# Performance work log

Measured on AMD Instinct MI355X. Metric: run time of the kernel, lower is better.

## Reference

```python
"""Hybrid streaming encoder trunk (Hymba-style parallel head groups, DeepNorm post-LN), one inference step.

Each of DEPTH layers:
  z = x @ w_in  (one combined projection, columns partitioned among three head groups)
  group A: gated linear attention (GLA, 4 heads, dk=64, dv=128, low-rank rank-16 forget gate, per-token recurrence, blocked by CHUNK)
  group B: stick-breaking attention (4 heads x 64, strictly causal, no softmax, no positional encoding, 128-query blocks)
  group C: short gated convolution (256 channels): B * causal_depthwise_conv3(C * h)
  mix = concat(A, B, C) @ w_out
  x = LN(alpha * x + mix);  x = LN(alpha * x + relu(x @ w_up)^2 @ w_down)
An input LayerNorm (ln_in) normalises the trunk input so every group reads a normalised stream.

Inputs:
  x_prompt   (BATCH, SEQ, D_MODEL)            first SEQ frames of BATCH new streams (positions 0..SEQ-1)
  x_sample   (DEC_BATCH, DEC_SEQ, D_MODEL)    next frames of DEC_BATCH running streams (positions PAST_LEN..)
  cache_sb_k (DEPTH, DEC_BATCH, PAST_LEN, SB_HEADS, SB_DH)  stick-breaking keys of the cached frames
  cache_sb_v (DEPTH, DEC_BATCH, PAST_LEN, SB_HEADS, SB_DH)  stick-breaking values of the cached frames
  state_gla  (DEPTH, DEC_BATCH, GLA_HEADS, GLA_DK, GLA_DV)  GLA recurrent matrix state
  state_conv (DEPTH, DEC_BATCH, CONV_W-1, CONV_CH)          last (CONV_W-1) conv input rows
  weights (stacked over DEPTH where per-layer)

Returns the tuple
  (y_prompt      (BATCH, SEQ, D_MODEL),
   y_sample      (DEC_BATCH, DEC_SEQ, D_MODEL),
   new_sb_k_p    (DEPTH, BATCH, SEQ, SB_HEADS, SB_DH),
   new_sb_v_p    (DEPTH, BATCH, SEQ, SB_HEADS, SB_DH),
   gla_state_p   (DEPTH, BATCH, GLA_HEADS, GLA_DK, GLA_DV),
   conv_state_p  (DEPTH, BATCH, CONV_W-1, CONV_CH),
   new_sb_k_s    (DEPTH, DEC_BATCH, DEC_SEQ, SB_HEADS, SB_DH),
   new_sb_v_s    (DEPTH, DEC_BATCH, DEC_SEQ, SB_HEADS, SB_DH),
   gla_state_s   (DEPTH, DEC_BATCH, GLA_HEADS, GLA_DK, GLA_DV),
   conv_state_s  (DEPTH, DEC_BATCH, CONV_W-1, CONV_CH))
"""
import jax, jax.numpy as jnp
from jax import lax

D_MODEL = 1024
BATCH = 2
SEQ = 16384
DEPTH = 2
DEC_BATCH = 8
DEC_SEQ = 64
PAST_LEN = 4096

CHUNK = 64
GLA_HEADS = 4
GLA_DK = 64
GLA_DV = 128
GLA_GATE_RANK = 16
GLA_TAU = 16.0
GLA_W = GLA_HEADS * GLA_DV
GLA_KW = GLA_HEADS * GLA_DK
SB_HEADS = 4
SB_DH = 64
SB_W = SB_HEADS * SB_DH
SB_QBLOCK = 128
SB_KBLOCK = 128
CONV_CH = 256
CONV_W = 3
MIX_W = GLA_W + SB_W + CONV_CH
D_FF = 4 * D_MODEL
LN_EPS = 1e-5
DEEPNORM_ALPHA = (2 * DEPTH) ** 0.25
DEEPNORM_BETA = (8 * DEPTH) ** -0.25
SPLITS = (GLA_KW, GLA_KW, GLA_W, GLA_W, GLA_GATE_RANK, SB_W, SB_W, SB_W, CONV_CH, CONV_CH, CONV_CH)
N_IN = GLA_KW * 2 + GLA_W * 2 + GLA_GATE_RANK + SB_W * 3 + CONV_CH * 3


def layer_norm(x, g, b):
    xf = x.astype(jnp.float32)
    mu = xf.mean(-1, keepdims=True)
    var = jnp.square(xf - mu).mean(-1, keepdims=True)
    return ((xf - mu) * lax.rsqrt(var + LN_EPS) * g + b).astype(x.dtype)


def split_cols(z):
    outs, idx = [], 0
    for n in SPLITS:
        outs.append(z[..., idx:idx + n])
        idx += n
    return outs


def gla_chunk(S, q, k, v, lg):
    C = q.shape[2]
    b = jnp.cumsum(lg, axis=2)
    causal = jnp.tril(jnp.ones((C, C), dtype=bool))
    diff = b[:, :, :, None, :] - b[:, :, None, :, :]
    decay = jnp.exp(jnp.where(causal[None, None, :, :, None], diff, -jnp.inf))
    att = jnp.einsum('bhtk,bhsk,bhtsk->bhts', q, k, decay)
    o = (jnp.einsum('bhtk,bhkv->bhtv', q * jnp.exp(b), S)
         + jnp.einsum('bhts,bhsv->bhtv', att, v))
    b_last = b[:, :, -1:, :]
    S_new = (jnp.exp(b_last[:, :, 0, :])[..., None] * S
             + jnp.einsum('bhsk,bhsv->bhkv', k * jnp.exp(b_last - b), v))
    return S_new, o


def gla_seq(S0, q, k, v, lg):
    B, T = q.shape[0], q.shape[1]
    C = min(CHUNK, T)
    n = T // C

    def to_blocks(a):
        return a.reshape(B, n, C, a.shape[2], a.shape[3]).transpose(1, 0, 3, 2, 4)

    S_fin, o = lax.scan(lambda S, xs: gla_chunk(S, *xs), S0,
                        (to_blocks(q), to_blocks(k), to_blocks(v), to_blocks(lg)))
    o = o.transpose(1, 0, 3, 2, 4).reshape(B, T, GLA_HEADS, GLA_DV)
    return S_fin, o


def sb_block(q, q_pos, k, v):
    B, Qb, K = q.shape[0], q.shape[1], k.shape[1]
    nb = K // SB_KBLOCK
    k_pos = jnp.arange(K, dtype=jnp.int32)
    z = jnp.einsum('bqhd,bkhd->bhqk', q, k).astype(jnp.float32) * (SB_DH ** -0.5)
    mask = k_pos[None, :] < q_pos[:, None]
    lk = jnp.where(mask, jax.nn.log_sigmoid(-z), 0.0)
    lkb = lk.reshape(B, SB_HEADS, Qb, nb, SB_KBLOCK)
    later = (jnp.arange(SB_KBLOCK)[:, None] > jnp.arange(SB_KBLOCK)[None, :]).astype(jnp.float32)
    after_in = jnp.einsum('bhqnj,js->bhqns', lkb, later, precision=lax.Precision.HIGHEST)
    bsum = lkb.sum(-1)
    suff = bsum.sum(-1, keepdims=True) - jnp.cumsum(bsum, axis=-1)
    after = (after_in + suff[..., None]).reshape(B, SB_HEADS, Qb, K)
    A = jnp.exp(jnp.where(mask, jax.nn.log_sigmoid(z) + after, -jnp.inf))
    return jnp.einsum('bhqk,bkhd->bqhd', A.astype(v.dtype), v)


def sb_attention(q, k, v, past_len):
    B, T = q.shape[0], q.shape[1]
    Qb = min(SB_QBLOCK, T)
    n = T // Qb
    outs = []
    for i in range(n):
        q_pos = past_len + i * Qb + jnp.arange(Qb, dtype=jnp.int32)
        kend = past_len + (i + 1) * Qb
        kpad = -(-kend // SB_KBLOCK) * SB_KBLOCK
        kk, vv = k[:, :kend], v[:, :kend]
        if kpad > kend:
            padw = ((0, 0), (0, kpad - kend), (0, 0), (0, 0))
            kk, vv = jnp.pad(kk, padw), jnp.pad(vv, padw)
        outs.append(sb_block(q[:, i * Qb:(i + 1) * Qb], q_pos, kk, vv))
    return jnp.concatenate(outs, axis=1).reshape(B, T, SB_W)


def short_conv(u, prev, w):
    T = u.shape[1]
    up = jnp.concatenate([prev.astype(u.dtype), u], axis=1)
    y = w[CONV_W - 1] * up[:, CONV_W - 1:CONV_W - 1 + T]
    for i in range(CONV_W - 1):
        y = y + w[i] * up[:, i:i + T]
    return y, up[:, -(CONV_W - 1):]


def token_mixer(x, w_in, w_gate_up, b_gate, gla_norm_g, conv_w, w_out,
                past_k, past_v, S0, conv_prev, past_len):
    B, T, _ = x.shape
    f32 = jnp.float32
    gq, gk, gv, gr, glow, sq, sk, sv, cb, cc, ch = split_cols(x @ w_in)

    def heads(a, h):
        return a.reshape(B, T, h, -1)

    lg = jax.nn.log_sigmoid((glow @ w_gate_up + b_gate).astype(f32)) / GLA_TAU
    S_fin, go = gla_seq(S0.astype(f32),
                        heads(gq, GLA_HEADS).astype(f32) * (GLA_DK ** -0.5),
                        heads(gk, GLA_HEADS).astype(f32),
                        heads(gv, GLA_HEADS).astype(f32),
                        heads(lg, GLA_HEADS))
    go = go * lax.rsqrt(jnp.mean(go * go, axis=-1, keepdims=True) + LN_EPS)
    go = go.reshape(B, T, GLA_W).astype(x.dtype) * gla_norm_g * jax.nn.silu(gr)

    k_new, v_new = heads(sk, SB_HEADS), heads(sv, SB_HEADS)
    if past_k is None:
        k_all, v_all = k_new, v_new
    else:
        k_all = jnp.concatenate([past_k.astype(k_new.dtype), k_new], axis=1)
        v_all = jnp.concatenate([past_v.astype(v_new.dtype), v_new], axis=1)
    so = sb_attention(heads(sq, SB_HEADS), k_all, v_all, past_len)

    cy, conv_state = short_conv(cc * ch, conv_prev, conv_w)
    co = cb * cy

    out = jnp.concatenate([go, so, co], axis=-1) @ w_out
    return out, k_new, v_new, S_fin.astype(x.dtype), conv_state


def setup_inputs(seed: int = 0) -> dict:
    key = jax.random.key(seed)
    ks = jax.random.split(key, 24)

    def nrm(k, shape, s=1.0):
        return jax.random.normal(k, shape, jnp.float32) * s

    return {
        "x_prompt": nrm(ks[0], (BATCH, SEQ, D_MODEL)),
        "x_sample": nrm(ks[1], (DEC_BATCH, DEC_SEQ, D_MODEL)),
        "cache_sb_k": nrm(ks[2], (DEPTH, DEC_BATCH, PAST_LEN, SB_HEADS, SB_DH)),
        "cache_sb_v": nrm(ks[3], (DEPTH, DEC_BATCH, PAST_LEN, SB_HEADS, SB_DH)),
        "state_gla": nrm(ks[4], (DEPTH, DEC_BATCH, GLA_HEADS, GLA_DK, GLA_DV), 2.0),
        "state_conv": nrm(ks[5], (DEPTH, DEC_BATCH, CONV_W - 1, CONV_CH)),
        "ln_in_g": 1.0 + nrm(ks[6], (D_MODEL,), 0.02),
        "ln_in_b": nrm(ks[7], (D_MODEL,), 0.02),
        "w_in": nrm(ks[8], (DEPTH, D_MODEL, N_IN), D_MODEL ** -0.5),
        "w_gate_up": nrm(ks[9], (DEPTH, GLA_GATE_RANK, GLA_KW), GLA_GATE_RANK ** -0.5),
        "b_gate": nrm(ks[10], (DEPTH, GLA_KW), 0.02),
        "gla_norm_g": 1.0 + nrm(ks[11], (DEPTH, GLA_W), 0.02),
        "conv_w": nrm(ks[12], (DEPTH, CONV_W, CONV_CH), CONV_W ** -0.5),
        "w_out": nrm(ks[13], (DEPTH, MIX_W, D_MODEL), MIX_W ** -0.5 * DEEPNORM_BETA),
        "ln1_g": 1.0 + nrm(ks[14], (DEPTH, D_MODEL), 0.02),
        "ln1_b": nrm(ks[15], (DEPTH, D_MODEL), 0.02),
        "w_up": nrm(ks[16], (DEPTH, D_MODEL, D_FF), D_MODEL ** -0.5),
        "w_down": nrm(ks[17], (DEPTH, D_FF, D_MODEL), D_FF ** -0.5 * DEEPNORM_BETA),
        "ln2_g": 1.0 + nrm(ks[18], (DEPTH, D_MODEL), 0.02),
        "ln2_b": nrm(ks[19], (DEPTH, D_MODEL), 0.02),
    }


def reference(x_prompt, x_sample, cache_sb_k, cache_sb_v, state_gla, state_conv,
              ln_in_g, ln_in_b, w_in, w_gate_up, b_gate, gla_norm_g, conv_w, w_out,
              ln1_g, ln1_b, w_up, w_down, ln2_g, ln2_b):

    def trunk(x, c_k, c_v, s_gla, s_conv):
        B = x.shape[0]
        past_len = 0 if c_k is None else c_k.shape[2]
        x = layer_norm(x, ln_in_g, ln_in_b)
        ks_, vs_, gs_, cs_ = [], [], [], []
        for l in range(DEPTH):
            if c_k is None:
                pk, pv = None, None
                S0 = jnp.zeros((B, GLA_HEADS, GLA_DK, GLA_DV), jnp.float32)
                cprev = jnp.zeros((B, CONV_W - 1, CONV_CH), x.dtype)
            else:
                pk, pv, S0, cprev = c_k[l], c_v[l], s_gla[l], s_conv[l]
            mix, kn, vn, Sf, cst = token_mixer(x, w_in[l], w_gate_up[l], b_gate[l], gla_norm_g[l],
                                               conv_w[l], w_out[l], pk, pv, S0, cprev, past_len)
            x = layer_norm(DEEPNORM_ALPHA * x + mix, ln1_g[l], ln1_b[l])
            ff = jnp.square(jax.nn.relu(x @ w_up[l])) @ w_down[l]
            x = layer_norm(DEEPNORM_ALPHA * x + ff, ln2_g[l], ln2_b[l])
            ks_.append(kn); vs_.append(vn); gs_.append(Sf); cs_.append(cst)
        return x, jnp.stack(ks_), jnp.stack(vs_), jnp.stack(gs_), jnp.stack(cs_)

    y_prompt, k_p, v_p, gla_p, conv_p = trunk(x_prompt, None, None, None, None)
    y_sample, k_s, v_s, gla_s, conv_s = trunk(x_sample, cache_sb_k, cache_sb_v, state_gla, state_conv)
    return (y_prompt, y_sample, k_p, v_p, gla_p, conv_p, k_s, v_s, gla_s, conv_s)
```

## Files before the change

kernel.hip:

```cpp
#include <hip/hip_runtime.h>
#include <hip/hip_cooperative_groups.h>
#include <cstdio>
#include <cstdint>
namespace cg = cooperative_groups;
namespace pg8 {
#define PG8_LAS __attribute__((address_space(3)))
typedef unsigned short bf16_t;
typedef short bf16x8 __attribute__((ext_vector_type(8)));
typedef float f32x4 __attribute__((ext_vector_type(4)));
typedef unsigned u32x4 __attribute__((ext_vector_type(4)));
constexpr int BM = 256, BK = 64, HALF = 128, HTB = HALF * BK * 2  , STAGE_BYTES = 8 * HTB, NXCD = 8, WGM = 8;

__host__ __device__ __forceinline__ int lds_byte(int r, int c) { const int st = (r >> 4) * 2 + (c >> 5), rr = r & 15, cc = c & 31, ob = rr * 64 + cc * 2; return st * 1024 + (ob ^ (((ob >> 9) & 1) << 5)); }
__host__ __device__ __forceinline__ void stage_rc(int b, int& R, int& C) { const int st = b / 1024, sb = b % 1024, swz = sb ^ (((sb >> 9) & 1) << 5); R = (st >> 1) * 16 + swz / 64; C = (st & 1) * 32 + (swz % 64) / 2; }
__host__ __device__ __forceinline__ int perm32(int rho) { const int n = rho >> 4, i = rho & 15; return 8 * (i >> 2) + 4 * n + (i & 3); }

struct Unit { int pm, pn; };
struct Gemm { const bf16_t* A; const bf16_t* Bt; int M, N, K; };

struct StaticOrder {
    int nM, nN, nwg, G, c;
    __host__ __device__ void init(int M, int N, int G_, int c_) { nM = M / BM; nN = N / BM; nwg = nM * nN; G = G_; c = c_; }
    __host__ __device__ bool next(int i, Unit& u) const {
        const long L = (long)i * G + c; if (L >= nwg) return false;
        int wgid = (int)L; { const int q = nwg / NXCD, r = nwg % NXCD, xcd = wgid % NXCD, off = wgid / NXCD; wgid = (xcd < r ? xcd * (q + 1) : r * (q + 1) + (xcd - r) * q) + off; }
        const int nig = WGM * nN, gid = wgid / nig, fm = gid * WGM, gsz = (nM - fm) < WGM ? (nM - fm) : WGM;
        u.pm = fm + ((wgid % nig) % gsz); u.pn = (wgid % nig) / gsz; return true;
    }
    __device__ __forceinline__ void a_ready(const Unit&) const {}
    __device__ __forceinline__ void done(const Unit&) const {}
};

__device__ __forceinline__ unsigned cvt_pk_bf16(float lo, float hi) { unsigned r; asm volatile("v_cvt_pk_bf16_f32 %0, %1, %2" : "=v"(r) : "v"(lo), "v"(hi)); return r; }
typedef unsigned u32x4 __attribute__((ext_vector_type(4)));
__device__ __forceinline__ float bf_lo(unsigned w) { return __builtin_bit_cast(float, w << 16); }
__device__ __forceinline__ float bf_hi(unsigned w) { return __builtin_bit_cast(float, w & 0xffff0000u); }

struct EpiZ {
    static constexpr bool PERM = true, AFTER_DRAIN = false;
    bf16_t* Zp; float* out; int l;
    __device__ __forceinline__ void operator()(const f32x4 (&acc)[2][2][4][2], const Unit& u, int wr, int wc, int fr, int fq) const {
        constexpr int ldz = 3328; constexpr size_t O_KP = 34078720, O_VP = 50855936, O_KS = 67766272, O_VS = 68028416;
        const int row0 = u.pm * BM + wr * 64 + fr, colt = wc * 32 + 8 * fq, col0 = u.pn * BM + colt;
        const bool smp = u.pm >= 128; const bool kvt = (u.pn == 7) || (u.pn == 8);
        const size_t fbase = smp ? ((u.pn == 7 ? O_KS : O_VS) + (size_t)l * 131072) : ((u.pn == 7 ? O_KP : O_VP) + (size_t)l * 8388608);
        float* fo = out + fbase + (size_t)(row0 - (smp ? 32768 : 0)) * 256 + colt;
#pragma unroll
        for (int ai = 0; ai < 2; ++ai)
#pragma unroll
            for (int m = 0; m < 4; ++m) { const int ro = ai * HALF + m * 16; bf16_t* rowp = Zp + (size_t)(row0 + ro) * ldz + col0;
#pragma unroll
                for (int bj = 0; bj < 2; ++bj) { const f32x4 v0 = acc[ai][bj][m][0], v1 = acc[ai][bj][m][1];
                    u32x4 w; w.x = cvt_pk_bf16(v0[0], v0[1]); w.y = cvt_pk_bf16(v0[2], v0[3]); w.z = cvt_pk_bf16(v1[0], v1[1]); w.w = cvt_pk_bf16(v1[2], v1[3]);
                    *(u32x4*)(rowp + bj * HALF) = w;
                    if (kvt) { float* p = fo + (size_t)ro * 256 + bj * HALF; *(f32x4*)p = v0; *(f32x4*)(p + 4) = v1; } }
                asm volatile("" ::: "memory"); }
    }
};
struct EpiT {
    static constexpr bool PERM = true, AFTER_DRAIN = false;
    const bf16_t* X; float* T;
    __device__ __forceinline__ void operator()(const f32x4 (&acc)[2][2][4][2], const Unit& u, int wr, int wc, int fr, int fq) const {
        constexpr float alpha = 1.41421356237309515f;
        const int row0 = u.pm * BM + wr * 64 + fr, col0 = u.pn * BM + wc * 32 + 8 * fq;
#pragma unroll
        for (int ai = 0; ai < 2; ++ai)
#pragma unroll
            for (int m = 0; m < 4; ++m) { const size_t off = (size_t)(row0 + ai * HALF + m * 16) * 1024 + col0;
#pragma unroll
                for (int bj = 0; bj < 2; ++bj) { const u32x4 xw = *(const u32x4*)(X + off + bj * HALF);
                    f32x4 v0 = acc[ai][bj][m][0], v1 = acc[ai][bj][m][1];
                    v0[0] += alpha * bf_lo(xw.x); v0[1] += alpha * bf_hi(xw.x); v0[2] += alpha * bf_lo(xw.y); v0[3] += alpha * bf_hi(xw.y);
                    v1[0] += alpha * bf_lo(xw.z); v1[1] += alpha * bf_hi(xw.z); v1[2] += alpha * bf_lo(xw.w); v1[3] += alpha * bf_hi(xw.w);
                    float* p = T + off + bj * HALF; *(f32x4*)p = v0; *(f32x4*)(p + 4) = v1; }
                asm volatile("" ::: "memory"); }
    }
};
struct EpiH {
    static constexpr bool PERM = true, AFTER_DRAIN = false;
    bf16_t* Hp;
    __device__ __forceinline__ void operator()(const f32x4 (&acc)[2][2][4][2], const Unit& u, int wr, int wc, int fr, int fq) const {
        constexpr int ldh = 4096; const int row0 = u.pm * BM + wr * 64 + fr, col0 = u.pn * BM + wc * 32 + 8 * fq;
#pragma unroll
        for (int ai = 0; ai < 2; ++ai)
#pragma unroll
            for (int m = 0; m < 4; ++m) { bf16_t* rowp = Hp + (size_t)(row0 + ai * HALF + m * 16) * ldh + col0;
#pragma unroll
                for (int bj = 0; bj < 2; ++bj) { f32x4 v0 = acc[ai][bj][m][0], v1 = acc[ai][bj][m][1];
#pragma unroll
                    for (int e = 0; e < 4; ++e) { const float a = v0[e] > 0.f ? v0[e] : 0.f, b = v1[e] > 0.f ? v1[e] : 0.f; v0[e] = a * a; v1[e] = b * b; }
                    u32x4 w; w.x = cvt_pk_bf16(v0[0], v0[1]); w.y = cvt_pk_bf16(v0[2], v0[3]); w.z = cvt_pk_bf16(v1[0], v1[1]); w.w = cvt_pk_bf16(v1[2], v1[3]);
                    *(u32x4*)(rowp + bj * HALF) = w; }
                asm volatile("" ::: "memory"); }
    }
};
template <class Epi, class Sched, bool ALIGN_EPI = false, bool SP2 = false>
__device__ __forceinline__ void gemm_phase(PG8_LAS unsigned char* lds, const Gemm g, const Sched& S, const Epi& E) {
    int tid_ = threadIdx.x; asm volatile("" : "+v"(tid_));
    const int tid = tid_, wid = __builtin_amdgcn_readfirstlane(tid >> 6), lane = tid & 63, wr = wid >> 2, wc = wid & 3, fr = lane & 15, fq = lane >> 4;
    const int K = g.K, nt = K / BK;
    unsigned voffA[2], voffB[2];
#pragma unroll
    for (int i = 0; i < 2; ++i) { int R, C; stage_rc(tid * 16 + i * 8192, R, C); const int Rb = Epi::PERM ? ((R & ~31) + perm32(R & 31)) : R;
        voffA[i] = (unsigned)(R * K + C) * 2u; voffB[i] = (unsigned)(Rb * K + C) * 2u; }
    const size_t kstep = (size_t)(BK * 2);
    const size_t hstep = (size_t)HALF * K * 2;
    const size_t tstep = 2 * hstep;
    const unsigned ldsw = (unsigned)wid * 1024u;
    const int aoff = lds_byte(wr * 64 + fr, fq * 8), boff = lds_byte(wc * 32 + fr, fq * 8);
#define PG8_SA(b, h) (((b) * 2 + (h)) * HTB)
#define PG8_SB(b, h) ((4 + (b) * 2 + (h)) * HTB)
#define PG8_STAGE(bufoff, gbase, voff) do { _Pragma("unroll") for (int _i = 0; _i < 2; ++_i) \
        __builtin_amdgcn_global_load_lds((const unsigned*)((const char*)(gbase) + (voff)[_i]), (PG8_LAS unsigned*)(lds + (bufoff) + ldsw + _i * 8192), 16, 0, 0); } while (0)
#define PG8_LDA(dst, b, h) do { _Pragma("unroll") for (int m = 0; m < 4; ++m) _Pragma("unroll") for (int k = 0; k < 2; ++k) dst[m][k] = *(const PG8_LAS bf16x8*)(lds + PG8_SA(b, h) + aoff + m * 2048 + k * 1024); } while (0)
#define PG8_LDB(dst, b, h) do { _Pragma("unroll") for (int n = 0; n < 2; ++n) _Pragma("unroll") for (int k = 0; k < 2; ++k) dst[n][k] = *(const PG8_LAS bf16x8*)(lds + PG8_SB(b, h) + boff + n * 2048 + k * 1024); } while (0)
#define PG8_MMA(ai, bj, At, Bt) do { __builtin_amdgcn_s_setprio(1); _Pragma("unroll") for (int m = 0; m < 4; ++m) _Pragma("unroll") for (int n = 0; n < 2; ++n) _Pragma("unroll") for (int k = 0; k < 2; ++k) \
        acc[ai][bj][m][n] = __builtin_amdgcn_mfma_f32_16x16x32_bf16(Bt[n][k], At[m][k], acc[ai][bj][m][n], 0, 0, 0); __builtin_amdgcn_s_setprio(0); } while (0)
#define PG8_WAIT_V(n) asm volatile("s_waitcnt vmcnt(" #n ")" ::: "memory")
#define PG8_WAIT_L(n) asm volatile("s_waitcnt lgkmcnt(" #n ")" ::: "memory")
#define PG8_BAR __builtin_amdgcn_s_barrier()
#define PG8_SCHED __builtin_amdgcn_sched_barrier(0)
    Unit cur, nxt; int ui = 0;
    if (!S.next(0, cur)) return;
    f32x4 acc[2][2][4][2];
#pragma unroll
    for (int a = 0; a < 2; ++a)
#pragma unroll
        for (int b = 0; b < 2; ++b)
#pragma unroll
            for (int m = 0; m < 4; ++m)
#pragma unroll
                for (int n = 0; n < 2; ++n) acc[a][b][m][n] = (f32x4){0.f, 0.f, 0.f, 0.f};
    bf16x8 At[4][2], B0[2][2], B1[2][2];
    const char* cA = (const char*)g.A + (size_t)cur.pm * tstep; const char* cB = (const char*)g.Bt + (size_t)cur.pn * tstep;
    S.a_ready(cur);
    if constexpr (SP2) {
        PG8_STAGE(PG8_SB(0, 0), cB, voffB); PG8_STAGE(PG8_SB(0, 1), cB + hstep, voffB); PG8_STAGE(PG8_SA(0, 0), cA, voffA); PG8_STAGE(PG8_SA(0, 1), cA + hstep, voffA);
        if (wr == 1) PG8_BAR;
        PG8_WAIT_V(2); PG8_BAR;
        PG8_STAGE(PG8_SB(1, 0), cB + kstep, voffB); PG8_STAGE(PG8_SA(1, 0), cA + kstep, voffA); PG8_STAGE(PG8_SB(1, 1), cB + hstep + kstep, voffB);
        PG8_WAIT_V(6); PG8_BAR;
    } else {
        PG8_STAGE(PG8_SB(0, 0), cB, voffB); PG8_STAGE(PG8_SA(0, 0), cA, voffA); PG8_STAGE(PG8_SB(0, 1), cB + hstep, voffB); PG8_STAGE(PG8_SA(0, 1), cA + hstep, voffA);
        if (wr == 1) PG8_BAR;
        PG8_WAIT_V(4); PG8_BAR;
        PG8_STAGE(PG8_SB(1, 0), cB + kstep, voffB); PG8_STAGE(PG8_SA(1, 0), cA + kstep, voffA); PG8_STAGE(PG8_SB(1, 1), cB + hstep + kstep, voffB);
        PG8_WAIT_V(6); PG8_BAR;
    }
    for (;;) {
        const bool has_next = S.next(ui + 1, nxt);
        const char* nA = has_next ? (const char*)g.A + (size_t)nxt.pm * tstep : cA; const char* nB = has_next ? (const char*)g.Bt + (size_t)nxt.pn * tstep : cB;
        for (int t = 0; t < nt; t += 2) {
            const bool last = (t == nt - 2);
            const char* a1 = cA + (size_t)(t + 1) * kstep;
            const char* a2 = last ? nA : cA + (size_t)(t + 2) * kstep; const char* b2 = last ? nB : cB + (size_t)(t + 2) * kstep;
            const char* a3 = a2 + kstep; const char* b3 = b2 + kstep;
            if (last && has_next) S.a_ready(nxt);
            if constexpr (SP2) {
            PG8_LDB(B0, 0, 0); PG8_LDB(B1, 0, 1); PG8_SCHED; PG8_LDA(At, 0, 0); PG8_STAGE(PG8_SA(1, 1), a1 + hstep, voffA);
            PG8_WAIT_V(8); PG8_WAIT_L(0); PG8_BAR; PG8_MMA(0, 0, At, B0); PG8_MMA(0, 1, At, B1); PG8_BAR; PG8_SCHED;
            PG8_LDA(At, 0, 1); PG8_STAGE(PG8_SB(0, 0), b2, voffB); PG8_STAGE(PG8_SB(0, 1), b2 + hstep, voffB); PG8_STAGE(PG8_SA(0, 0), a2, voffA);
            PG8_WAIT_V(8); PG8_WAIT_L(0); PG8_BAR; PG8_MMA(1, 0, At, B0); PG8_MMA(1, 1, At, B1); PG8_BAR; PG8_SCHED;
            PG8_LDB(B0, 1, 0); PG8_LDB(B1, 1, 1); PG8_SCHED; PG8_LDA(At, 1, 0); PG8_STAGE(PG8_SA(0, 1), a2 + hstep, voffA);
            PG8_WAIT_V(8); PG8_WAIT_L(0); PG8_BAR; PG8_MMA(0, 0, At, B0); PG8_MMA(0, 1, At, B1); PG8_BAR; PG8_SCHED;
            PG8_LDA(At, 1, 1); PG8_STAGE(PG8_SB(1, 0), b3, voffB); PG8_STAGE(PG8_SB(1, 1), b3 + hstep, voffB); PG8_STAGE(PG8_SA(1, 0), a3, voffA);
            PG8_WAIT_V(8); PG8_WAIT_L(0); PG8_BAR; PG8_MMA(1, 0, At, B0); PG8_MMA(1, 1, At, B1); PG8_BAR; PG8_SCHED;
            } else {
            PG8_LDB(B0, 0, 0); PG8_SCHED; PG8_LDA(At, 0, 0); PG8_STAGE(PG8_SA(1, 1), a1 + hstep, voffA);
            PG8_WAIT_L(8); PG8_BAR; PG8_WAIT_L(0); PG8_MMA(0, 0, At, B0); PG8_BAR; PG8_SCHED;
            PG8_LDB(B1, 0, 1); PG8_STAGE(PG8_SB(0, 0), b2, voffB);
            PG8_BAR; PG8_WAIT_L(0); PG8_MMA(0, 1, At, B1); PG8_BAR;
            PG8_LDA(At, 0, 1); PG8_STAGE(PG8_SA(0, 0), a2, voffA);
            PG8_BAR; PG8_WAIT_L(0); PG8_MMA(1, 0, At, B0); PG8_BAR; PG8_SCHED;
            PG8_STAGE(PG8_SB(0, 1), b2 + hstep, voffB);
            PG8_WAIT_V(6); PG8_BAR; PG8_MMA(1, 1, At, B1); PG8_BAR;
            PG8_LDB(B0, 1, 0); PG8_SCHED; PG8_LDA(At, 1, 0); PG8_STAGE(PG8_SA(0, 1), a2 + hstep, voffA);
            PG8_WAIT_L(8); PG8_BAR; PG8_WAIT_L(0); PG8_MMA(0, 0, At, B0); PG8_BAR; PG8_SCHED;
            PG8_LDB(B1, 1, 1); PG8_STAGE(PG8_SB(1, 0), b3, voffB);
            PG8_BAR; PG8_WAIT_L(0); PG8_MMA(0, 1, At, B1); PG8_BAR;
            PG8_LDA(At, 1, 1); PG8_STAGE(PG8_SA(1, 0), a3, voffA);
            PG8_BAR; PG8_WAIT_L(0); PG8_MMA(1, 0, At, B0); PG8_BAR; PG8_SCHED;
            PG8_STAGE(PG8_SB(1, 1), b3 + hstep, voffB);
            PG8_WAIT_V(6); PG8_BAR; PG8_MMA(1, 1, At, B1); PG8_BAR;
            }
        }
        if constexpr (ALIGN_EPI) { if (wr == 0) PG8_BAR; }
        if constexpr (!Epi::AFTER_DRAIN) { E(acc, cur, wr, wc, fr, fq); S.done(cur); }
        if (!has_next) break;
#pragma unroll
        for (int a = 0; a < 2; ++a)
#pragma unroll
            for (int b = 0; b < 2; ++b)
#pragma unroll
                for (int m = 0; m < 4; ++m)
#pragma unroll
                    for (int n = 0; n < 2; ++n) acc[a][b][m][n] = (f32x4){0.f, 0.f, 0.f, 0.f};
        cur = nxt; cA = nA; cB = nB; ++ui;
        if constexpr (ALIGN_EPI) { if (wr == 1) PG8_BAR; }
    }
    PG8_WAIT_V(0);
    if constexpr (!ALIGN_EPI) { if (wr == 0) PG8_BAR; }
    PG8_BAR;
    if constexpr (Epi::AFTER_DRAIN) { E.fused(acc, cur, wr, wc, fr, fq, lds, wid, lane); S.done(cur); }
#undef PG8_SA
#undef PG8_SB
#undef PG8_STAGE
#undef PG8_LDA
#undef PG8_LDB
#undef PG8_MMA
#undef PG8_WAIT_V
#undef PG8_WAIT_L
#undef PG8_BAR
#undef PG8_SCHED
}
}

constexpr int DM = 1024, NB_P = 2, SEQ = 16384, DEPTH = 2, NB_S = 8, SEQ_S = 64, PAST = 4096, FF = 4096;
constexpr int MP = NB_P * SEQ, MS = NB_S * SEQ_S, MT = MP + MS;
constexpr int NIN = 3088, NZ = 3328;
constexpr int ZQ = 0, ZK = 256, ZV = 512, ZR = 1024, ZSQ = 1536, ZSK = 1792, ZSV = 2048, ZCB = 2304, ZCC = 2560, ZCH = 2816, ZGLOW = 3072;
constexpr float LN_EPS = 1e-5f;
constexpr float ALPHA = 1.41421356237309515f;
constexpr int NWAVES = 8, NTHR = 512;
constexpr size_t O_Y = 0, O_KP = 34078720, O_VP = 50855936, O_GP = 67633152, O_CP = 67764224, O_KS = 67766272, O_VS = 68028416, O_GS = 68290560, O_CS = 68814848, O_END = 68823040;
constexpr size_t MiB = 1u << 20;
constexpr size_t WS_W = 1 * MiB;
constexpr size_t W_LAYER = (size_t)NZ * DM * 2 + (size_t)DM * DM * 2 + (size_t)FF * DM * 2 * 2;
constexpr size_t WOFF_OUT = (size_t)NZ * DM * 2, WOFF_UP = WOFF_OUT + (size_t)DM * DM * 2, WOFF_DOWN = WOFF_UP + (size_t)FF * DM * 2;
constexpr size_t WS_X = 50 * MiB;
constexpr size_t WS_Z = 115 * MiB;
constexpr size_t WS_MIX = WS_Z + (size_t)MT * NZ * 2;
constexpr size_t WS_H = WS_Z;
constexpr size_t WS_U = 392 * MiB;
constexpr int NGT = 8 * 256 + 32;
constexpr size_t WS_S = WS_U + (size_t)NGT * 8192 * 4;
constexpr size_t WS_D = WS_S + (size_t)NGT * 8192 * 2;
constexpr size_t WS_END = WS_D + (size_t)NGT * 64 * 4;
static_assert(WS_W + 2 * W_LAYER <= WS_X && WS_X + (size_t)MT * DM * 2 <= WS_Z && WS_MIX + (size_t)MT * DM * 2 <= WS_U && WS_H + (size_t)MT * FF * 2 <= WS_U && WS_END <= 512 * MiB, "ws map");
constexpr int LDS_BYTES = 147456;

#define LAS __attribute__((address_space(3)))
typedef unsigned short bf16;
typedef float f32x4 __attribute__((ext_vector_type(4)));
typedef short bf16x8 __attribute__((ext_vector_type(8)));
typedef short bf16x4 __attribute__((ext_vector_type(4)));
typedef unsigned u32x4 __attribute__((ext_vector_type(4)));
typedef unsigned u32x2 __attribute__((ext_vector_type(2)));
using pg8::cvt_pk_bf16; using pg8::bf_lo; using pg8::bf_hi;
__device__ __forceinline__ bf16 f2bf(float f) { return (bf16)(cvt_pk_bf16(f, 0.f) & 0xffffu); }
__device__ __forceinline__ float bf2f(bf16 b) { return __builtin_bit_cast(float, (unsigned)b << 16); }
constexpr float LOG2E = 1.4426950408889634f, LN2 = 0.6931471805599453f;
__device__ __forceinline__ float fexp(float x) { return __builtin_amdgcn_exp2f(x * LOG2E); }
__device__ __forceinline__ float softplus(float z) { const float e = __builtin_amdgcn_exp2f(-__builtin_fabsf(z) * LOG2E); return __builtin_fmaxf(z, 0.f) + LN2 * __builtin_amdgcn_logf(1.f + e); }
__device__ __forceinline__ f32x4 mfma16(bf16x8 a, bf16x8 b, f32x4 c) { return __builtin_amdgcn_mfma_f32_16x16x32_bf16(a, b, c, 0, 0, 0); }
__device__ __forceinline__ int otid() { int t = threadIdx.x; asm volatile("" : "+v"(t)); return t; }
__device__ __forceinline__ float wave_sum(float v) {
#pragma unroll
    for (int o = 1; o < 64; o <<= 1) v += __shfl_xor(v, o);
    return v;
}

struct Args {
    const float* xp; const float* xs; const float* ck; const float* cv; const float* sg; const float* sc;
    const float* ln_in_g; const float* ln_in_b; const float* w_in; const float* w_gate_up; const float* b_gate; const float* gla_norm_g; const float* conv_w; const float* w_out;
    const float* ln1_g; const float* ln1_b; const float* w_up; const float* w_down; const float* ln2_g; const float* ln2_b;
    float* out; unsigned char* ws;
};
typedef const __attribute__((address_space(4))) Args* CArgs;
__device__ __forceinline__ CArgs get_args() { CArgs p = (CArgs)__builtin_amdgcn_kernarg_segment_ptr(); asm volatile("" : "+s"(p)); return p; }

__device__ __forceinline__ void p0_transpose_item(const float* W, int ldw, int K, bf16* WT, int n0, int src0, int nvalid, int k0, LAS float* scr, int lane) {
    const int c = lane & 31; const bool ok = c < nvalid;
#pragma unroll 8
    for (int i = 0; i < 32; ++i) { const int kk = 2 * i + (lane >> 5); scr[kk * 33 + c] = ok ? W[(size_t)(k0 + kk) * ldw + src0 + c] : 0.f; }
    asm volatile("s_waitcnt lgkmcnt(0)" ::: "memory");
    const int c8 = lane & 7;
#pragma unroll
    for (int j = 0; j < 4; ++j) { const int n = (lane >> 3) + 8 * j; const LAS float* s = scr + (8 * c8) * 33 + n;
        u32x4 o; o.x = cvt_pk_bf16(s[0 * 33], s[1 * 33]); o.y = cvt_pk_bf16(s[2 * 33], s[3 * 33]); o.z = cvt_pk_bf16(s[4 * 33], s[5 * 33]); o.w = cvt_pk_bf16(s[6 * 33], s[7 * 33]);
        *(u32x4*)(WT + (size_t)(n0 + n) * K + k0 + 8 * c8) = o; }
    asm volatile("s_waitcnt lgkmcnt(0)" ::: "memory");
}
__device__ __forceinline__ void ln_row(const float* xrow, const float* g, const float* b, bf16* outb, float* outf, int lane) {
    const f32x4* xr = (const f32x4*)xrow + lane;
    f32x4 v[4]; float s = 0.f;
#pragma unroll
    for (int j = 0; j < 4; ++j) { v[j] = xr[64 * j]; s += (v[j].x + v[j].y) + (v[j].z + v[j].w); }
    const float mean = wave_sum(s) * (1.f / DM); float s2 = 0.f;
#pragma unroll
    for (int j = 0; j < 4; ++j) { v[j] = v[j] - mean; s2 += (v[j].x * v[j].x + v[j].y * v[j].y) + (v[j].z * v[j].z + v[j].w * v[j].w); }
    const float rstd = 1.f / sqrtf(wave_sum(s2) * (1.f / DM) + LN_EPS);
#pragma unroll
    for (int j = 0; j < 4; ++j) { const f32x4 gg = ((const f32x4*)g)[lane + 64 * j], bb = ((const f32x4*)b)[lane + 64 * j]; const f32x4 o = v[j] * rstd * gg + bb;
        if (outb) { u32x2 w; w.x = cvt_pk_bf16(o.x, o.y); w.y = cvt_pk_bf16(o.z, o.w); ((u32x2*)outb)[lane + 64 * j] = w; }
        if (outf) ((f32x4*)outf)[lane + 64 * j] = o; }
}

__device__ __forceinline__ void p0_prologue(CArgs A, LAS unsigned char* lds, int gw, int ngw, int wave, int lane) {
    LAS float* scr = (LAS float*)(lds + wave * 16384);
    constexpr int I_IN = 16 * (NZ / 32), I_OUT = 16 * 32, I_UP = 16 * (FF / 32), I_DOWN = (FF / 64) * 32, I_L = I_IN + I_OUT + I_UP + I_DOWN;
    for (int it = gw; it < 2 * I_L; it += ngw) {
        const int l = it / I_L; int r = it % I_L; unsigned char* wb = A->ws + WS_W + (size_t)l * W_LAYER;
        if (r < I_IN) { const int nblk = NZ / 32, kb = r / nblk, nb = r % nblk, n0 = 32 * nb; int src0, nv;
            if (n0 < 1536) { src0 = n0; nv = 32; } else if (n0 < 3072) { src0 = n0 + 16; nv = 32; } else if (n0 == 3072) { src0 = 1536; nv = 16; } else { src0 = 0; nv = 0; }
            p0_transpose_item(A->w_in + (size_t)l * DM * NIN, NIN, DM, (bf16*)wb, n0, src0, nv, 64 * kb, scr, lane); continue; }
        r -= I_IN;
        if (r < I_OUT) { const int kb = r / 32, nb = r % 32; p0_transpose_item(A->w_out + (size_t)l * DM * DM, DM, DM, (bf16*)(wb + WOFF_OUT), 32 * nb, 32 * nb, 32, 64 * kb, scr, lane); continue; }
        r -= I_OUT;
        if (r < I_UP) { const int kb = r / 128, nb = r % 128; p0_transpose_item(A->w_up + (size_t)l * DM * FF, FF, DM, (bf16*)(wb + WOFF_UP), 32 * nb, 32 * nb, 32, 64 * kb, scr, lane); continue; }
        r -= I_UP;
        { const int kb = r / 32, nb = r % 32; p0_transpose_item(A->w_down + (size_t)l * FF * DM, DM, FF, (bf16*)(wb + WOFF_DOWN), 32 * nb, 32 * nb, 32, 64 * kb, scr, lane); }
    }
    bf16* X = (bf16*)(A->ws + WS_X);
    for (int m = gw; m < MT; m += ngw) { const float* src = (m < MP) ? A->xp + (size_t)m * DM : A->xs + (size_t)(m - MP) * DM; ln_row(src, A->ln_in_g, A->ln_in_b, X + (size_t)m * DM, nullptr, lane); }
}

constexpr int SB_KS = 72, SB_VS = 136;
constexpr int SB_OFF_K = 0, SB_OFF_V = 128 * SB_KS * 2, SB_OFF_F = SB_OFF_V + 64 * SB_VS * 2;
__device__ __forceinline__ bf16x8 cvt8(const float* p) { const f32x4 a = *(const f32x4*)p, b = *(const f32x4*)(p + 4); u32x4 w; w.x = cvt_pk_bf16(a.x, a.y); w.y = cvt_pk_bf16(a.z, a.w); w.z = cvt_pk_bf16(b.x, b.y); w.w = cvt_pk_bf16(b.z, b.w); return __builtin_bit_cast(bf16x8, w); }
__device__ __forceinline__ void sb_attn_unit(LAS unsigned char* lds, const bf16* Z, const float* cacheK, const float* cacheV, bf16* MIX, int sample, int b, int h, int qb) {
    const int tid = otid(), lane = tid & 63, wave = __builtin_amdgcn_readfirstlane(tid >> 6), r = lane & 15, quad = lane >> 4;
    LAS bf16* Ks = (LAS bf16*)(lds + SB_OFF_K); LAS bf16* Vt = (LAS bf16*)(lds + SB_OFF_V); volatile LAS unsigned* flags = (volatile LAS unsigned*)(lds + SB_OFF_F);
    const int nq = sample ? 64 : 128;
    const size_t rowbase = sample ? (size_t)(MP + b * 64) : (size_t)b * SEQ + (size_t)qb * 128;
    const int qpos0 = sample ? PAST : qb * 128, kb_diag = sample ? 32 : qb;
    const bool wactive = wave * 16 < nq;
    bf16x8 qf[2];
    { const bf16* qp = Z + (rowbase + (wactive ? wave * 16 + r : 0)) * NZ + ZSQ + h * 64 + quad * 8; qf[0] = *(const bf16x8*)qp; qf[1] = *(const bf16x8*)(qp + 32); }
    const int tq = qpos0 + wave * 16 + r;
    float carry = 0.f;
    f32x4 oacc[4];
#pragma unroll
    for (int i = 0; i < 4; ++i) oacc[i] = (f32x4){0.f, 0.f, 0.f, 0.f};
    for (int kb = kb_diag; kb >= 0; --kb) {
#pragma unroll
        for (int i = 0; i < 2; ++i) {
            const int ch = tid + i * 512, key = ch >> 3, c8 = (ch & 7) * 8;
            bf16x8 kv, vv;
            if (!sample) { const bf16* p = Z + ((size_t)b * SEQ + (size_t)kb * 128 + key) * NZ + h * 64 + c8; kv = *(const bf16x8*)(p + ZSK); vv = *(const bf16x8*)(p + ZSV); }
            else if (kb < 32) { const size_t o = (((size_t)b * PAST + (size_t)kb * 128 + key) * 4 + h) * 64 + c8; kv = cvt8(cacheK + o); vv = cvt8(cacheV + o); }
            else if (key < 64) { const bf16* p = Z + ((size_t)MP + b * 64 + key) * NZ + h * 64 + c8; kv = *(const bf16x8*)(p + ZSK); vv = *(const bf16x8*)(p + ZSV); }
            else { kv = (bf16x8){0, 0, 0, 0, 0, 0, 0, 0}; vv = kv; }
            *(LAS bf16x8*)(Ks + key * SB_KS + c8) = kv;
#pragma unroll
            for (int e = 0; e < 8; ++e) Vt[(c8 + e) * SB_VS + key] = (bf16)vv[e];
        }
        __syncthreads();
        bool done = true;
        if (wactive) {
            f32x4 z[8], xl[8];
#pragma unroll
            for (int kt = 0; kt < 8; ++kt) { z[kt] = (f32x4){0.f, 0.f, 0.f, 0.f};
#pragma unroll
                for (int ks = 0; ks < 2; ++ks) { const bf16x8 a = *(const LAS bf16x8*)(Ks + (16 * kt + r) * SB_KS + ks * 32 + quad * 8); z[kt] = mfma16(a, qf[ks], z[kt]); } }
            const bool diag = (kb == kb_diag);
            float G[8], T[8];
#pragma unroll
            for (int kt = 0; kt < 8; ++kt) {
                float g = 0.f;
#pragma unroll
                for (int j = 0; j < 4; ++j) { const float zz = z[kt][j] * 0.125f; const int kabs = kb * 128 + 16 * kt + 4 * quad + j; const bool valid = !diag || (kabs < tq);
                    const float sp = softplus(zz); xl[kt][j] = valid ? -sp : 0.f; z[kt][j] = valid ? (zz - sp) : -1e30f; g += xl[kt][j]; }
                const float b_ = __shfl_xor(g, 16), c_ = __shfl_xor(g, 32), d_ = __shfl_xor(g, 48);
                T[kt] = (g + b_) + (c_ + d_);
                G[kt] = quad == 0 ? (b_ + c_ + d_) : quad == 1 ? (c_ + d_) : quad == 2 ? b_ : 0.f;
            }
            float after = carry; unsigned pk[8][2];
#pragma unroll
            for (int kt = 7; kt >= 0; --kt) {
                const float a3 = after + G[kt], a2 = a3 + xl[kt][3], a1 = a2 + xl[kt][2], a0 = a1 + xl[kt][1];
                const float p0 = fexp(z[kt][0] + a0), p1 = fexp(z[kt][1] + a1), p2 = fexp(z[kt][2] + a2), p3 = fexp(z[kt][3] + a3);
                pk[kt][0] = cvt_pk_bf16(p0, p1); pk[kt][1] = cvt_pk_bf16(p2, p3);
                after += T[kt];
            }
            carry = after;
#pragma unroll
            for (int i = 0; i < 4; ++i) {
                u32x4 pw; pw.x = pk[2 * i][0]; pw.y = pk[2 * i][1]; pw.z = pk[2 * i + 1][0]; pw.w = pk[2 * i + 1][1];
                const bf16x8 pb = __builtin_bit_cast(bf16x8, pw);
#pragma unroll
                for (int dt = 0; dt < 4; ++dt) {
                    const LAS bf16* vp = Vt + (16 * dt + r) * SB_VS + 32 * i + 4 * quad;
                    const u32x2 lo = *(const LAS u32x2*)vp, hi = *(const LAS u32x2*)(vp + 16);
                    u32x4 vw; vw.x = lo.x; vw.y = lo.y; vw.z = hi.x; vw.w = hi.y;
                    oacc[dt] = mfma16(__builtin_bit_cast(bf16x8, vw), pb, oacc[dt]);
                }
            }
            done = __all(carry < -104.f);
        }
        if (lane == 0) flags[wave] = done ? 1u : 0u;
        __syncthreads();
        unsigned alld = 1u;
#pragma unroll
        for (int w = 0; w < 8; ++w) alld &= flags[w];
        if (alld) break;
    }
    if (wactive) {
        bf16* op = MIX + (rowbase + wave * 16 + r) * DM + 512 + h * 64 + 4 * quad;
#pragma unroll
        for (int dt = 0; dt < 4; ++dt) { u32x2 w; w.x = cvt_pk_bf16(oacc[dt][0], oacc[dt][1]); w.y = cvt_pk_bf16(oacc[dt][2], oacc[dt][3]); *(u32x2*)(op + 16 * dt) = w; }
    }
    __syncthreads();
}

constexpr int GS = 72;
constexpr int G_OFF_B = 0, G_OFF_PART = 16384, G_OFF_QS = 18432, G_OFF_KS = 27648, G_OFF_KLT = 36864, G_OFF_VT = 46080, G_OFF_ATT = 64512, G_OFF_ST = 73728, G_OFF_WG = 92160, G_OFF_SSQ = 96256, G_OFF_GLW = 96768;
__device__ __forceinline__ void gla_unit(LAS unsigned char* lds, const int mode, const bf16* Z, const float* Wg, const float* bg, const float* gnorm, float* U, bf16* Sb, float* Dd, bf16* MIX, size_t rowbase, int h, int gt) {
    const int tid = otid(), lane = tid & 63, wave = __builtin_amdgcn_readfirstlane(tid >> 6), r = lane & 15, quad = lane >> 4;
    LAS float* bsm = (LAS float*)(lds + G_OFF_B); LAS float* part = (LAS float*)(lds + G_OFF_PART);
    LAS bf16* qs = (LAS bf16*)(lds + G_OFF_QS); LAS bf16* ks = (LAS bf16*)(lds + G_OFF_KS); LAS bf16* klT = (LAS bf16*)(lds + G_OFF_KLT);
    LAS bf16* Vt = (LAS bf16*)(lds + G_OFF_VT); LAS bf16* att = (LAS bf16*)(lds + G_OFF_ATT); LAS bf16* St = (LAS bf16*)(lds + G_OFF_ST);
    LAS float* wg = (LAS float*)(lds + G_OFF_WG); LAS float* ssq = (LAS float*)(lds + G_OFF_SSQ); LAS float* glw = (LAS float*)(lds + G_OFF_GLW);
#pragma unroll
    for (int i = 0; i < 2; ++i) { const int e = tid + i * 512; wg[e] = Wg[(e >> 6) * 256 + h * 64 + (e & 63)]; glw[e] = bf2f(Z[(rowbase + (e >> 4)) * NZ + ZGLOW + (e & 15)]); }
#pragma unroll
    for (int i = 0; i < 2; ++i) { const int ch = tid + i * 512, s = ch >> 4, c8 = (ch & 15) * 8; const bf16x8 vv = *(const bf16x8*)(Z + (rowbase + s) * NZ + ZV + h * 128 + c8);
#pragma unroll
        for (int e = 0; e < 8; ++e) Vt[(c8 + e) * GS + s] = (bf16)vv[e]; }
    if (mode == 1) {
#pragma unroll
        for (int i = 0; i < 2; ++i) { const int ch = tid + i * 512, v = ch >> 3, c8 = (ch & 7) * 8; *(LAS bf16x8*)(St + v * GS + c8) = *(const bf16x8*)(Sb + (size_t)gt * 8192 + v * 64 + c8); }
    }
    __syncthreads();
    { const int k = lane, seg = wave; float loc[8]; float run = 0.f; const float bias = bg[h * 64 + k];
#pragma unroll
        for (int tt = 0; tt < 8; ++tt) { const int t = seg * 8 + tt; float pre = bias;
#pragma unroll
            for (int i = 0; i < 16; ++i) pre += glw[t * 16 + i] * wg[i * 64 + k];
            const float lg = -softplus(-pre) * (1.f / 16.f); run += lg; loc[tt] = run; }
        part[seg * 64 + k] = run;
        __syncthreads();
        float pre = 0.f;
#pragma unroll
        for (int s2 = 0; s2 < 8; ++s2) pre += (s2 < seg) ? part[s2 * 64 + k] : 0.f;
#pragma unroll
        for (int tt = 0; tt < 8; ++tt) bsm[(seg * 8 + tt) * 64 + k] = pre + loc[tt];
    }
    __syncthreads();
    { const int t = tid >> 3, c8 = (tid & 7) * 8; const bf16* zp = Z + (rowbase + t) * NZ + h * 64 + c8;
        const bf16x8 k8 = *(const bf16x8*)(zp + ZK);
        if (mode == 1) { const bf16x8 q8 = *(const bf16x8*)(zp + ZQ); float qv[8], kv[8];
#pragma unroll
            for (int e = 0; e < 8; ++e) { const float bb = bsm[t * 64 + c8 + e]; qv[e] = bf2f((bf16)q8[e]) * 0.125f * fexp(bb); kv[e] = bf2f((bf16)k8[e]) * fexp(-bb); }
            u32x4 w; w.x = cvt_pk_bf16(qv[0], qv[1]); w.y = cvt_pk_bf16(qv[2], qv[3]); w.z = cvt_pk_bf16(qv[4], qv[5]); w.w = cvt_pk_bf16(qv[6], qv[7]); *(LAS u32x4*)(qs + t * GS + c8) = w;
            w.x = cvt_pk_bf16(kv[0], kv[1]); w.y = cvt_pk_bf16(kv[2], kv[3]); w.z = cvt_pk_bf16(kv[4], kv[5]); w.w = cvt_pk_bf16(kv[6], kv[7]); *(LAS u32x4*)(ks + t * GS + c8) = w;
        } else {
#pragma unroll
            for (int e = 0; e < 8; ++e) { const float bb = bsm[t * 64 + c8 + e], bl = bsm[63 * 64 + c8 + e]; klT[(c8 + e) * GS + t] = f2bf(bf2f((bf16)k8[e]) * fexp(bl - bb)); }
            if (tid < 64) Dd[(size_t)gt * 64 + tid] = fexp(bsm[63 * 64 + tid]);
        }
    }
    __syncthreads();
    if (mode == 0) {
#pragma unroll
        for (int nt = 0; nt < 4; ++nt) { f32x4 c = (f32x4){0.f, 0.f, 0.f, 0.f};
#pragma unroll
            for (int k0 = 0; k0 < 2; ++k0) { const bf16x8 a = *(const LAS bf16x8*)(Vt + (16 * wave + r) * GS + k0 * 32 + quad * 8), bq = *(const LAS bf16x8*)(klT + (16 * nt + r) * GS + k0 * 32 + quad * 8); c = mfma16(a, bq, c); }
#pragma unroll
            for (int j = 0; j < 4; ++j) U[(size_t)gt * 8192 + (16 * wave + 4 * quad + j) * 64 + 16 * nt + r] = c[j]; }
    } else {
        { const int mt = wave >> 1;
#pragma unroll
            for (int n2 = 0; n2 < 2; ++n2) { const int nt = (wave & 1) * 2 + n2; f32x4 c = (f32x4){0.f, 0.f, 0.f, 0.f};
#pragma unroll
                for (int k0 = 0; k0 < 2; ++k0) { const bf16x8 a = *(const LAS bf16x8*)(qs + (16 * mt + r) * GS + k0 * 32 + quad * 8), bq = *(const LAS bf16x8*)(ks + (16 * nt + r) * GS + k0 * 32 + quad * 8); c = mfma16(a, bq, c); }
#pragma unroll
                for (int j = 0; j < 4; ++j) { const int t = 16 * mt + 4 * quad + j, s = 16 * nt + r; att[t * GS + s] = f2bf(s <= t ? c[j] : 0.f); } } }
        __syncthreads();
        const int mt = wave >> 1; f32x4 o[4]; float sq[4] = {0.f, 0.f, 0.f, 0.f};
#pragma unroll
        for (int n4 = 0; n4 < 4; ++n4) { const int nt = (wave & 1) * 4 + n4; f32x4 c = (f32x4){0.f, 0.f, 0.f, 0.f};
#pragma unroll
            for (int k0 = 0; k0 < 2; ++k0) { const bf16x8 a = *(const LAS bf16x8*)(att + (16 * mt + r) * GS + k0 * 32 + quad * 8), bq = *(const LAS bf16x8*)(Vt + (16 * nt + r) * GS + k0 * 32 + quad * 8); c = mfma16(a, bq, c); }
#pragma unroll
            for (int k0 = 0; k0 < 2; ++k0) { const bf16x8 a = *(const LAS bf16x8*)(qs + (16 * mt + r) * GS + k0 * 32 + quad * 8), bq = *(const LAS bf16x8*)(St + (16 * nt + r) * GS + k0 * 32 + quad * 8); c = mfma16(a, bq, c); }
            o[n4] = c;
#pragma unroll
            for (int j = 0; j < 4; ++j) sq[j] += c[j] * c[j]; }
#pragma unroll
        for (int j = 0; j < 4; ++j) { float v = sq[j]; v += __shfl_xor(v, 1); v += __shfl_xor(v, 2); v += __shfl_xor(v, 4); v += __shfl_xor(v, 8); sq[j] = v; }
        if (r == 0) {
#pragma unroll
            for (int j = 0; j < 4; ++j) ssq[(16 * mt + 4 * quad + j) * 2 + (wave & 1)] = sq[j]; }
        __syncthreads();
#pragma unroll
        for (int j = 0; j < 4; ++j) { const int t = 16 * mt + 4 * quad + j; const float rstd = 1.f / sqrtf((ssq[t * 2] + ssq[t * 2 + 1]) * (1.f / 128.f) + LN_EPS);
#pragma unroll
            for (int n4 = 0; n4 < 4; ++n4) { const int v = 16 * ((wave & 1) * 4 + n4) + r; const float gr = bf2f(Z[(rowbase + t) * NZ + ZR + h * 128 + v]);
                const float on = o[n4][j] * rstd;
                const float val = on * gnorm[h * 128 + v] * (gr / (1.f + fexp(-gr)));
                MIX[(rowbase + t) * DM + h * 128 + v] = f2bf(val); } }
    }
    __syncthreads();
}

__device__ __forceinline__ void gla_scan(CArgs A, int l, int gtid, int nthreads) {
    const float* U = (const float*)(A->ws + WS_U); bf16* Sb = (bf16*)(A->ws + WS_S); const float* Dd = (const float*)(A->ws + WS_D);
    for (int it = gtid; it < 65536 + 32 * 8192; it += nthreads) {
        if (it < 65536) { const int seq = it >> 13, e = it & 8191, k = e & 63, v = e >> 6; float S = 0.f;
#pragma unroll 8
            for (int c = 0; c < 256; ++c) { const size_t gt = (size_t)seq * 256 + c; Sb[gt * 8192 + e] = f2bf(S); S = Dd[gt * 64 + k] * S + U[gt * 8192 + e]; }
            A->out[O_GP + (size_t)l * 65536 + (size_t)seq * 8192 + k * 128 + v] = S;
        } else { const int p = it - 65536, sq = p >> 13, e = p & 8191, k = e & 63, v = e >> 6; const size_t gt = 2048 + sq;
            const float S0 = A->sg[(size_t)l * 262144 + (size_t)sq * 8192 + k * 128 + v];
            Sb[gt * 8192 + e] = f2bf(S0);
            A->out[O_GS + (size_t)l * 262144 + (size_t)sq * 8192 + k * 128 + v] = Dd[gt * 64 + k] * S0 + U[gt * 8192 + e]; }
    }
}

__device__ __forceinline__ void conv_phase(CArgs A, int l, int gtid, int nthreads) {
    const bf16* Z = (const bf16*)(A->ws + WS_Z); bf16* MIX = (bf16*)(A->ws + WS_MIX); const float* cw = A->conv_w + (size_t)l * 3 * 256;
    for (int it = gtid; it < MT * 32; it += nthreads) {
        const int row = it >> 5, c8 = (it & 31) * 8; int t, b, sample;
        if (row < MP) { sample = 0; b = row >> 14; t = row & (SEQ - 1); } else { sample = 1; b = (row - MP) >> 6; t = (row - MP) & 63; }
        const bf16* zp = Z + (size_t)row * NZ + c8;
        const u32x4 cb = *(const u32x4*)(zp + ZCB), cc0 = *(const u32x4*)(zp + ZCC), ch0 = *(const u32x4*)(zp + ZCH);
        float u0[8], u1[8], u2[8], cbf[8];
        { const unsigned* c = (const unsigned*)&cc0; const unsigned* hh = (const unsigned*)&ch0; const unsigned* bb = (const unsigned*)&cb;
#pragma unroll
          for (int e = 0; e < 4; ++e) { u0[2 * e] = bf_lo(c[e]) * bf_lo(hh[e]); u0[2 * e + 1] = bf_hi(c[e]) * bf_hi(hh[e]); cbf[2 * e] = bf_lo(bb[e]); cbf[2 * e + 1] = bf_hi(bb[e]); } }
#pragma unroll
        for (int d = 1; d <= 2; ++d) { float* ud = (d == 1) ? u1 : u2;
            if (t - d >= 0) { const bf16* zq = zp - (size_t)d * NZ; const u32x4 c1 = *(const u32x4*)(zq + ZCC), h1 = *(const u32x4*)(zq + ZCH); const unsigned* c = (const unsigned*)&c1; const unsigned* hh = (const unsigned*)&h1;
#pragma unroll
                for (int e = 0; e < 4; ++e) { ud[2 * e] = bf_lo(c[e]) * bf_lo(hh[e]); ud[2 * e + 1] = bf_hi(c[e]) * bf_hi(hh[e]); } }
            else if (sample) { const float* pv = A->sc + (((size_t)l * NB_S + b) * 2 + (2 + t - d)) * 256 + c8;
#pragma unroll
                for (int e = 0; e < 8; ++e) ud[e] = pv[e]; }
            else {
#pragma unroll
                for (int e = 0; e < 8; ++e) ud[e] = 0.f; } }
        float y[8];
#pragma unroll
        for (int e = 0; e < 8; ++e) y[e] = cbf[e] * (cw[512 + c8 + e] * u0[e] + cw[256 + c8 + e] * u1[e] + cw[c8 + e] * u2[e]);
        u32x4 w; w.x = cvt_pk_bf16(y[0], y[1]); w.y = cvt_pk_bf16(y[2], y[3]); w.z = cvt_pk_bf16(y[4], y[5]); w.w = cvt_pk_bf16(y[6], y[7]);
        *(u32x4*)(MIX + (size_t)row * DM + 768 + c8) = w;
        const int T = sample ? SEQ_S : SEQ;
        if (t >= T - 2) { float* o = sample ? A->out + O_CS + (((size_t)l * NB_S + b) * 2 + (t - (T - 2))) * 256 + c8 : A->out + O_CP + (((size_t)l * NB_P + b) * 2 + (t - (T - 2))) * 256 + c8;
#pragma unroll
            for (int e = 0; e < 8; ++e) o[e] = u0[e]; }
    }
}

__device__ __forceinline__ void phase_gemm_in(LAS unsigned char* lds, int l) {
    CArgs A = get_args(); const int G = gridDim.x, bx = blockIdx.x;
    pg8::Gemm g{(const bf16*)(A->ws + WS_X), (const bf16*)(A->ws + WS_W + (size_t)l * W_LAYER), MT, NZ, DM}; pg8::StaticOrder S; S.init(MT, NZ, G, bx);
    pg8::EpiZ E{(bf16*)(A->ws + WS_Z), A->out, l};
    pg8::gemm_phase<pg8::EpiZ, pg8::StaticOrder, true, true>(lds, g, S, E);
}
__device__ __forceinline__ void phase_gemm_out(LAS unsigned char* lds, int l) {
    CArgs A = get_args(); const int G = gridDim.x, bx = blockIdx.x;
    pg8::Gemm g{(const bf16*)(A->ws + WS_MIX), (const bf16*)(A->ws + WS_W + (size_t)l * W_LAYER + WOFF_OUT), MT, DM, DM}; pg8::StaticOrder S; S.init(MT, DM, G, bx);
    pg8::EpiT E{(const bf16*)(A->ws + WS_X), A->out + O_Y};
    pg8::gemm_phase<pg8::EpiT, pg8::StaticOrder, true, true>(lds, g, S, E);
}
__device__ __forceinline__ void phase_gemm_up(LAS unsigned char* lds, int l) {
    CArgs A = get_args(); const int G = gridDim.x, bx = blockIdx.x;
    pg8::Gemm g{(const bf16*)(A->ws + WS_X), (const bf16*)(A->ws + WS_W + (size_t)l * W_LAYER + WOFF_UP), MT, FF, DM}; pg8::StaticOrder S; S.init(MT, FF, G, bx);
    pg8::EpiH E{(bf16*)(A->ws + WS_H)};
    pg8::gemm_phase<pg8::EpiH, pg8::StaticOrder, true, true>(lds, g, S, E);
}
__device__ __forceinline__ void phase_gemm_down(LAS unsigned char* lds, int l) {
    CArgs A = get_args(); const int G = gridDim.x, bx = blockIdx.x;
    pg8::Gemm g{(const bf16*)(A->ws + WS_H), (const bf16*)(A->ws + WS_W + (size_t)l * W_LAYER + WOFF_DOWN), MT, DM, FF}; pg8::StaticOrder S; S.init(MT, DM, G, bx);
    pg8::EpiT E{(const bf16*)(A->ws + WS_X), A->out + O_Y};
    pg8::gemm_phase<pg8::EpiT, pg8::StaticOrder, true, true>(lds, g, S, E);
}
__device__ __forceinline__ void gt_rows(int gt, size_t& rowbase, int& h) {
    if (gt < 2048) { const int bh = gt >> 8, c = gt & 255; h = bh & 3; rowbase = (size_t)(bh >> 2) * SEQ + (size_t)c * 64; } else { const int s = gt - 2048; h = s & 3; rowbase = (size_t)MP + (size_t)(s >> 2) * 64; }
}
__device__ __forceinline__ void phase_mix_local(LAS unsigned char* lds, int l) {
    CArgs A = get_args(); const int G = gridDim.x, bx = blockIdx.x;
    const bf16* Z = (const bf16*)(A->ws + WS_Z); bf16* MIX = (bf16*)(A->ws + WS_MIX);
    const float* ck = A->ck + (size_t)l * NB_S * PAST * 256; const float* cv = A->cv + (size_t)l * NB_S * PAST * 256;
    constexpr int NSB = 1024 + 32;
    for (int u = bx; u < NSB; u += G) {
        if (u < 1024) { const int qb = 127 - (u >> 3), bh = u & 7; sb_attn_unit(lds, Z, ck, cv, MIX, 0, bh >> 2, bh & 3, qb); }
        else { const int s = u - 1024; sb_attn_unit(lds, Z, ck, cv, MIX, 1, s >> 2, s & 3, 0); }
    }
    const float* Wg = A->w_gate_up + (size_t)l * 16 * 256; const float* bg = A->b_gate + (size_t)l * 256; const float* gn = A->gla_norm_g + (size_t)l * 512;
    float* U = (float*)(A->ws + WS_U); bf16* Sb = (bf16*)(A->ws + WS_S); float* Dd = (float*)(A->ws + WS_D);
    for (int gt = bx; gt < NGT; gt += G) { size_t rowbase; int h; gt_rows(gt, rowbase, h); gla_unit(lds, 0, Z, Wg, bg, gn, U, Sb, Dd, MIX, rowbase, h, gt); }
    conv_phase(A, l, bx * NTHR + otid(), G * NTHR);
}
__device__ __forceinline__ void phase_gla_out(LAS unsigned char* lds, int l) {
    CArgs A = get_args(); const int G = gridDim.x, bx = blockIdx.x;
    const bf16* Z = (const bf16*)(A->ws + WS_Z); bf16* MIX = (bf16*)(A->ws + WS_MIX);
    const float* Wg = A->w_gate_up + (size_t)l * 16 * 256; const float* bg = A->b_gate + (size_t)l * 256; const float* gn = A->gla_norm_g + (size_t)l * 512;
    float* U = (float*)(A->ws + WS_U); bf16* Sb = (bf16*)(A->ws + WS_S); float* Dd = (float*)(A->ws + WS_D);
    for (int gt = bx; gt < NGT; gt += G) { size_t rowbase; int h; gt_rows(gt, rowbase, h); gla_unit(lds, 1, Z, Wg, bg, gn, U, Sb, Dd, MIX, rowbase, h, gt); }
}
__device__ __forceinline__ void phase_ln(int l, int which) {
    CArgs A = get_args(); const int tid = otid(); const int G = gridDim.x, bx = blockIdx.x, lane = tid & 63, wave = tid >> 6;
    const int gw = bx * NWAVES + wave, ngw = G * NWAVES;
    float* T = A->out + O_Y; bf16* X = (bf16*)(A->ws + WS_X);
    const float* g = (which ? A->ln2_g : A->ln1_g) + (size_t)l * DM; const float* b = (which ? A->ln2_b : A->ln1_b) + (size_t)l * DM;
    const bool last = which && (l == DEPTH - 1);
    for (int m = gw; m < MT; m += ngw) ln_row(T + (size_t)m * DM, g, b, last ? nullptr : X + (size_t)m * DM, last ? T + (size_t)m * DM : nullptr, lane);
}

__global__ void __launch_bounds__(NTHR, 2) hymba_fwd(Args Aunused) {
    extern __shared__ __attribute__((aligned(16))) unsigned char lds_raw[];
    LAS unsigned char* lds = (LAS unsigned char*)lds_raw;
    cg::grid_group grid = cg::this_grid();
    { CArgs A = get_args(); const int tid = otid(), wave = tid >> 6; p0_prologue(A, lds, blockIdx.x * NWAVES + wave, gridDim.x * NWAVES, wave, tid & 63); }
    grid.sync();
    for (int l = 0; l < DEPTH; ++l) {
#ifndef NO_GZ
        phase_gemm_in(lds, l);
#endif
        grid.sync();
#ifndef NO_MIXL
        phase_mix_local(lds, l);
#endif
        grid.sync();
        { CArgs A = get_args(); gla_scan(A, l, blockIdx.x * NTHR + otid(), gridDim.x * NTHR); }
        grid.sync();
#ifndef NO_GLAO
        phase_gla_out(lds, l);
#endif
        grid.sync();
#ifndef NO_GT
        phase_gemm_out(lds, l);
#endif
        grid.sync();
        phase_ln(l, 0);             grid.sync();
#ifndef NO_GH
        phase_gemm_up(lds, l);
#endif
        grid.sync();
#ifndef NO_GT
        phase_gemm_down(lds, l);
#endif
        grid.sync();
        phase_ln(l, 1);
        if (l + 1 < DEPTH) grid.sync();
    }
}

extern "C" void kernel_launch(void* const* d_in, const int* in_sizes, int n_in, void* d_out, int out_size, void* d_ws, size_t ws_size, hipStream_t stream) {
    static int grid = 0;
    if (grid == 0) {
        int dev = 0, cus = 0, per_cu = 0;
        hipGetDevice(&dev); hipDeviceGetAttribute(&cus, hipDeviceAttributeMultiprocessorCount, dev);
        hipFuncSetAttribute((const void*)hymba_fwd, hipFuncAttributeMaxDynamicSharedMemorySize, LDS_BYTES);
        if (hipOccupancyMaxActiveBlocksPerMultiprocessor(&per_cu, (const void*)hymba_fwd, NTHR, LDS_BYTES) != hipSuccess || per_cu < 1) { (void)hipGetLastError(); per_cu = 1; }
        grid = cus * per_cu;
        if (ws_size < WS_END || n_in != 20 || (size_t)out_size != O_END) fprintf(stderr, "kernel_launch: unexpected sizes ws %zu n_in %d out %d\n", ws_size, n_in, out_size);
    }
    Args a{};
    a.xp = (const float*)d_in[0]; a.xs = (const float*)d_in[1]; a.ck = (const float*)d_in[2]; a.cv = (const float*)d_in[3]; a.sg = (const float*)d_in[4]; a.sc = (const float*)d_in[5];
    a.ln_in_g = (const float*)d_in[6]; a.ln_in_b = (const float*)d_in[7]; a.w_in = (const float*)d_in[8]; a.w_gate_up = (const float*)d_in[9]; a.b_gate = (const float*)d_in[10];
    a.gla_norm_g = (const float*)d_in[11]; a.conv_w = (const float*)d_in[12]; a.w_out = (const float*)d_in[13]; a.ln1_g = (const float*)d_in[14]; a.ln1_b = (const float*)d_in[15];
    a.w_up = (const float*)d_in[16]; a.w_down = (const float*)d_in[17]; a.ln2_g = (const float*)d_in[18]; a.ln2_b = (const float*)d_in[19];
    a.out = (float*)d_out; a.ws = (unsigned char*)d_ws;
    void* args[] = {&a};
    hipError_t e = hipLaunchCooperativeKernel((const void*)hymba_fwd, dim3(grid), dim3(NTHR), args, LDS_BYTES, stream);
    if (e != hipSuccess) fprintf(stderr, "cooperative launch failed: %s (grid %d)\n", hipGetErrorString(e), grid);
}
```

Baseline: 3.393 ms.

## Replace grid syncs with XCD barrier, split small GEMMs, precompute GLA gate lowrank

Several independent changes. Cooperative grid.sync is replaced with a custom hierarchical per-XCD atomic barrier that has a spin timeout. The low-rank GLA gate projection is moved out of the input GEMM and into the LayerNorm pass, using weights staged in LDS, which narrows Z from 3328 to 3072 columns. The decode rows (512) now run through a separate small split-K MFMA GEMM instead of padding the big 256-row tiles. The GLA scan is rewritten with register prefetch and split across thread halves. These changes aim to cut barrier cost, wasted tile work on the small decode batch, and scan latency, at the cost of extra LN compute and a more fragile custom barrier.

```diff
diff --git a/kernel.hip b/kernel.hip
--- a/kernel.hip
+++ b/kernel.hip
@@ -40,7 +40,7 @@
     static constexpr bool PERM = true, AFTER_DRAIN = false;
     bf16_t* Zp; float* out; int l;
     __device__ __forceinline__ void operator()(const f32x4 (&acc)[2][2][4][2], const Unit& u, int wr, int wc, int fr, int fq) const {
-        constexpr int ldz = 3328; constexpr size_t O_KP = 34078720, O_VP = 50855936, O_KS = 67766272, O_VS = 68028416;
+        constexpr int ldz = 3072; constexpr size_t O_KP = 34078720, O_VP = 50855936, O_KS = 67766272, O_VS = 68028416;
         const int row0 = u.pm * BM + wr * 64 + fr, colt = wc * 32 + 8 * fq, col0 = u.pn * BM + colt;
         const bool smp = u.pm >= 128; const bool kvt = (u.pn == 7) || (u.pn == 8);
         const size_t fbase = smp ? ((u.pn == 7 ? O_KS : O_VS) + (size_t)l * 131072) : ((u.pn == 7 ? O_KP : O_VP) + (size_t)l * 8388608);
@@ -217,8 +217,8 @@
 
 constexpr int DM = 1024, NB_P = 2, SEQ = 16384, DEPTH = 2, NB_S = 8, SEQ_S = 64, PAST = 4096, FF = 4096;
 constexpr int MP = NB_P * SEQ, MS = NB_S * SEQ_S, MT = MP + MS;
-constexpr int NIN = 3088, NZ = 3328;
-constexpr int ZQ = 0, ZK = 256, ZV = 512, ZR = 1024, ZSQ = 1536, ZSK = 1792, ZSV = 2048, ZCB = 2304, ZCC = 2560, ZCH = 2816, ZGLOW = 3072;
+constexpr int NIN = 3088, NZ = 3072;
+constexpr int ZQ = 0, ZK = 256, ZV = 512, ZR = 1024, ZSQ = 1536, ZSK = 1792, ZSV = 2048, ZCB = 2304, ZCC = 2560, ZCH = 2816;
 constexpr float LN_EPS = 1e-5f;
 constexpr float ALPHA = 1.41421356237309515f;
 constexpr int NWAVES = 8, NTHR = 512;
@@ -235,7 +235,8 @@
 constexpr int NGT = 8 * 256 + 32;
 constexpr size_t WS_S = WS_U + (size_t)NGT * 8192 * 4;
 constexpr size_t WS_D = WS_S + (size_t)NGT * 8192 * 2;
-constexpr size_t WS_END = WS_D + (size_t)NGT * 64 * 4;
+constexpr size_t WS_GLOW = WS_D + (size_t)NGT * 64 * 4;
+constexpr size_t WS_END = WS_GLOW + (size_t)MT * 16 * 4;
 static_assert(WS_W + 2 * W_LAYER <= WS_X && WS_X + (size_t)MT * DM * 2 <= WS_Z && WS_MIX + (size_t)MT * DM * 2 <= WS_U && WS_H + (size_t)MT * FF * 2 <= WS_U && WS_END <= 512 * MiB, "ws map");
 constexpr int LDS_BYTES = 147456;
 
@@ -281,7 +282,7 @@
         *(u32x4*)(WT + (size_t)(n0 + n) * K + k0 + 8 * c8) = o; }
     asm volatile("s_waitcnt lgkmcnt(0)" ::: "memory");
 }
-__device__ __forceinline__ void ln_row(const float* xrow, const float* g, const float* b, bf16* outb, float* outf, int lane) {
+__device__ __forceinline__ void ln_row(const float* xrow, const float* g, const float* b, bf16* outb, float* outf, float* glow, const LAS float* Wl, int lane) {
     const f32x4* xr = (const f32x4*)xrow + lane;
     f32x4 v[4]; float s = 0.f;
 #pragma unroll
@@ -291,9 +292,26 @@
     for (int j = 0; j < 4; ++j) { v[j] = v[j] - mean; s2 += (v[j].x * v[j].x + v[j].y * v[j].y) + (v[j].z * v[j].z + v[j].w * v[j].w); }
     const float rstd = 1.f / sqrtf(wave_sum(s2) * (1.f / DM) + LN_EPS);
 #pragma unroll
-    for (int j = 0; j < 4; ++j) { const f32x4 gg = ((const f32x4*)g)[lane + 64 * j], bb = ((const f32x4*)b)[lane + 64 * j]; const f32x4 o = v[j] * rstd * gg + bb;
+    for (int j = 0; j < 4; ++j) { const f32x4 gg = ((const f32x4*)g)[lane + 64 * j], bb = ((const f32x4*)b)[lane + 64 * j]; const f32x4 o = v[j] * rstd * gg + bb; v[j] = o;
         if (outb) { u32x2 w; w.x = cvt_pk_bf16(o.x, o.y); w.y = cvt_pk_bf16(o.z, o.w); ((u32x2*)outb)[lane + 64 * j] = w; }
         if (outf) ((f32x4*)outf)[lane + 64 * j] = o; }
+    if (glow) {
+        float p[16];
+#pragma unroll
+        for (int jj = 0; jj < 16; ++jj) { float a = 0.f;
+#pragma unroll
+            for (int j = 0; j < 4; ++j) { const f32x4 w = *(const LAS f32x4*)(Wl + jj * 1024 + 256 * j + 4 * lane); a += (v[j].x * w.x + v[j].y * w.y) + (v[j].z * w.z + v[j].w * w.w); }
+            p[jj] = a; }
+#pragma unroll
+        for (int st = 0; st < 4; ++st) { const int n2 = 8 >> st, bit = 32 >> st; const bool hi = (lane & bit) != 0;
+#pragma unroll
+            for (int i = 0; i < 8; ++i) if (i < n2) { const float a = p[i], c = p[i + n2]; const float keep = hi ? c : a, send = hi ? a : c; p[i] = keep + __shfl_xor(send, bit); } }
+        float r0 = p[0]; r0 += __shfl_xor(r0, 2); r0 += __shfl_xor(r0, 1);
+        if ((lane & 3) == 0) glow[((lane >> 5) & 1) * 8 + ((lane >> 4) & 1) * 4 + ((lane >> 3) & 1) * 2 + ((lane >> 2) & 1)] = r0;
+    }
+}
+__device__ __forceinline__ void stage_wglow(const float* w_in_l, LAS float* Wl, int tid) {
+    for (int e = tid; e < 16384; e += NTHR) { const int k = e >> 4, jj = e & 15; Wl[jj * 1024 + k] = w_in_l[(size_t)k * NIN + 1536 + jj]; }
 }
 
 __device__ __forceinline__ void p0_prologue(CArgs A, LAS unsigned char* lds, int gw, int ngw, int wave, int lane) {
@@ -302,7 +320,7 @@
     for (int it = gw; it < 2 * I_L; it += ngw) {
         const int l = it / I_L; int r = it % I_L; unsigned char* wb = A->ws + WS_W + (size_t)l * W_LAYER;
         if (r < I_IN) { const int nblk = NZ / 32, kb = r / nblk, nb = r % nblk, n0 = 32 * nb; int src0, nv;
-            if (n0 < 1536) { src0 = n0; nv = 32; } else if (n0 < 3072) { src0 = n0 + 16; nv = 32; } else if (n0 == 3072) { src0 = 1536; nv = 16; } else { src0 = 0; nv = 0; }
+            if (n0 < 1536) { src0 = n0; nv = 32; } else { src0 = n0 + 16; nv = 32; }
             p0_transpose_item(A->w_in + (size_t)l * DM * NIN, NIN, DM, (bf16*)wb, n0, src0, nv, 64 * kb, scr, lane); continue; }
         r -= I_IN;
         if (r < I_OUT) { const int kb = r / 32, nb = r % 32; p0_transpose_item(A->w_out + (size_t)l * DM * DM, DM, DM, (bf16*)(wb + WOFF_OUT), 32 * nb, 32 * nb, 32, 64 * kb, scr, lane); continue; }
@@ -311,8 +329,9 @@
         r -= I_UP;
         { const int kb = r / 32, nb = r % 32; p0_transpose_item(A->w_down + (size_t)l * FF * DM, DM, FF, (bf16*)(wb + WOFF_DOWN), 32 * nb, 32 * nb, 32, 64 * kb, scr, lane); }
     }
-    bf16* X = (bf16*)(A->ws + WS_X);
-    for (int m = gw; m < MT; m += ngw) { const float* src = (m < MP) ? A->xp + (size_t)m * DM : A->xs + (size_t)(m - MP) * DM; ln_row(src, A->ln_in_g, A->ln_in_b, X + (size_t)m * DM, nullptr, lane); }
+    bf16* X = (bf16*)(A->ws + WS_X); float* GL = (float*)(A->ws + WS_GLOW); LAS float* Wl = (LAS float*)lds;
+    __syncthreads(); stage_wglow(A->w_in, Wl, wave * 64 + lane); __syncthreads();
+    for (int m = gw; m < MT; m += ngw) { const float* src = (m < MP) ? A->xp + (size_t)m * DM : A->xs + (size_t)(m - MP) * DM; ln_row(src, A->ln_in_g, A->ln_in_b, X + (size_t)m * DM, nullptr, GL + (size_t)m * 16, Wl, lane); }
 }
 
 constexpr int SB_KS = 72, SB_VS = 136;
@@ -405,14 +424,14 @@
 
 constexpr int GS = 72;
 constexpr int G_OFF_B = 0, G_OFF_PART = 16384, G_OFF_QS = 18432, G_OFF_KS = 27648, G_OFF_KLT = 36864, G_OFF_VT = 46080, G_OFF_ATT = 64512, G_OFF_ST = 73728, G_OFF_WG = 92160, G_OFF_SSQ = 96256, G_OFF_GLW = 96768;
-__device__ __forceinline__ void gla_unit(LAS unsigned char* lds, const int mode, const bf16* Z, const float* Wg, const float* bg, const float* gnorm, float* U, bf16* Sb, float* Dd, bf16* MIX, size_t rowbase, int h, int gt) {
+__device__ __forceinline__ void gla_unit(LAS unsigned char* lds, const int mode, const bf16* Z, const float* GL, const float* Wg, const float* bg, const float* gnorm, float* U, bf16* Sb, float* Dd, bf16* MIX, size_t rowbase, int h, int gt) {
     const int tid = otid(), lane = tid & 63, wave = __builtin_amdgcn_readfirstlane(tid >> 6), r = lane & 15, quad = lane >> 4;
     LAS float* bsm = (LAS float*)(lds + G_OFF_B); LAS float* part = (LAS float*)(lds + G_OFF_PART);
     LAS bf16* qs = (LAS bf16*)(lds + G_OFF_QS); LAS bf16* ks = (LAS bf16*)(lds + G_OFF_KS); LAS bf16* klT = (LAS bf16*)(lds + G_OFF_KLT);
     LAS bf16* Vt = (LAS bf16*)(lds + G_OFF_VT); LAS bf16* att = (LAS bf16*)(lds + G_OFF_ATT); LAS bf16* St = (LAS bf16*)(lds + G_OFF_ST);
     LAS float* wg = (LAS float*)(lds + G_OFF_WG); LAS float* ssq = (LAS float*)(lds + G_OFF_SSQ); LAS float* glw = (LAS float*)(lds + G_OFF_GLW);
 #pragma unroll
-    for (int i = 0; i < 2; ++i) { const int e = tid + i * 512; wg[e] = Wg[(e >> 6) * 256 + h * 64 + (e & 63)]; glw[e] = bf2f(Z[(rowbase + (e >> 4)) * NZ + ZGLOW + (e & 15)]); }
+    for (int i = 0; i < 2; ++i) { const int e = tid + i * 512; wg[e] = Wg[(e >> 6) * 256 + h * 64 + (e & 63)]; glw[e] = GL[rowbase * 16 + e]; }
 #pragma unroll
     for (int i = 0; i < 2; ++i) { const int ch = tid + i * 512, s = ch >> 4, c8 = (ch & 15) * 8; const bf16x8 vv = *(const bf16x8*)(Z + (rowbase + s) * NZ + ZV + h * 128 + c8);
 #pragma unroll
@@ -494,17 +513,36 @@
     __syncthreads();
 }
 
-__device__ __forceinline__ void gla_scan(CArgs A, int l, int gtid, int nthreads) {
-    const float* U = (const float*)(A->ws + WS_U); bf16* Sb = (bf16*)(A->ws + WS_S); const float* Dd = (const float*)(A->ws + WS_D);
-    for (int it = gtid; it < 65536 + 32 * 8192; it += nthreads) {
-        if (it < 65536) { const int seq = it >> 13, e = it & 8191, k = e & 63, v = e >> 6; float S = 0.f;
-#pragma unroll 8
-            for (int c = 0; c < 256; ++c) { const size_t gt = (size_t)seq * 256 + c; Sb[gt * 8192 + e] = f2bf(S); S = Dd[gt * 64 + k] * S + U[gt * 8192 + e]; }
-            A->out[O_GP + (size_t)l * 65536 + (size_t)seq * 8192 + k * 128 + v] = S;
-        } else { const int p = it - 65536, sq = p >> 13, e = p & 8191, k = e & 63, v = e >> 6; const size_t gt = 2048 + sq;
-            const float S0 = A->sg[(size_t)l * 262144 + (size_t)sq * 8192 + k * 128 + v];
+__device__ __forceinline__ void gla_scan(CArgs A, int l, int bx, int G, int tid) {
+    const float* __restrict__ U = (const float*)(A->ws + WS_U); bf16* __restrict__ Sb = (bf16*)(A->ws + WS_S); const float* __restrict__ Dd = (const float*)(A->ws + WS_D);
+    float* __restrict__ out = A->out;
+    if (tid < 256) {
+        for (int it = bx * 256 + tid; it < 65536; it += G * 256) {
+            const int seq = it >> 13, e = it & 8191, k = e & 63, v = e >> 6; float S = 0.f;
+            const float* up = U + (size_t)seq * 256 * 8192 + e; const float* dp = Dd + (size_t)seq * 256 * 64 + k; bf16* sp = Sb + (size_t)seq * 256 * 8192 + e;
+            float u[16], d[16];
+#pragma unroll
+            for (int i = 0; i < 16; ++i) { u[i] = up[(size_t)i * 8192]; d[i] = dp[i * 64]; }
+            for (int c0 = 0; c0 < 256; c0 += 16) {
+                float un[16], dn[16];
+                if (c0 + 16 < 256) {
+#pragma unroll
+                    for (int i = 0; i < 16; ++i) { un[i] = up[(size_t)(c0 + 16 + i) * 8192]; dn[i] = dp[(c0 + 16 + i) * 64]; }
+                }
+#pragma unroll
+                for (int i = 0; i < 16; ++i) { sp[(size_t)(c0 + i) * 8192] = f2bf(S); S = d[i] * S + u[i]; }
+#pragma unroll
+                for (int i = 0; i < 16; ++i) { u[i] = un[i]; d[i] = dn[i]; }
+            }
+            out[O_GP + (size_t)l * 65536 + (size_t)seq * 8192 + k * 128 + v] = S;
+        }
+    } else {
+        const float* __restrict__ sg = A->sg;
+        for (int p = bx * 256 + (tid - 256); p < 32 * 8192; p += G * 256) {
+            const int sq = p >> 13, e = p & 8191, k = e & 63, v = e >> 6; const size_t gt = 2048 + sq;
+            const float S0 = sg[(size_t)l * 262144 + (size_t)sq * 8192 + k * 128 + v];
             Sb[gt * 8192 + e] = f2bf(S0);
-            A->out[O_GS + (size_t)l * 262144 + (size_t)sq * 8192 + k * 128 + v] = Dd[gt * 64 + k] * S0 + U[gt * 8192 + e]; }
+            out[O_GS + (size_t)l * 262144 + (size_t)sq * 8192 + k * 128 + v] = Dd[gt * 64 + k] * S0 + U[gt * 8192 + e]; }
     }
 }
 
@@ -542,29 +580,188 @@
     }
 }
 
+template <int TM, int TN, int KS, class Epi>
+__device__ __forceinline__ void small_gemm(LAS unsigned char* lds, const bf16* __restrict__ Am, const bf16* __restrict__ Bt, const int N, const int K, const Epi& E) {
+    constexpr int WM = TM / 32, WN = TN / 32; static_assert(WM * WN * KS == 8, "8 waves");
+    const int tid = otid(), lane = tid & 63, wave = __builtin_amdgcn_readfirstlane(tid >> 6), r = lane & 15, quad = lane >> 4;
+    const int wk = wave / (WM * WN), wmn = wave % (WM * WN), wm = wmn / WN, wn = wmn % WN;
+    const int ntn = N / TN, ntiles = (MS / TM) * ntn, kper = K / KS, G = gridDim.x;
+    LAS f32x4* red = (LAS f32x4*)lds;
+    for (int t = blockIdx.x; t < ntiles; t += G) {
+        const int tm = t / ntn, tn = t % ntn, row0 = tm * TM + wm * 32, col0 = tn * TN + wn * 32;
+        f32x4 acc[2][2];
+#pragma unroll
+        for (int a = 0; a < 2; ++a)
+#pragma unroll
+            for (int c = 0; c < 2; ++c) acc[a][c] = (f32x4){0.f, 0.f, 0.f, 0.f};
+        const bf16* ap = Am + (size_t)(row0 + r) * K + wk * kper + quad * 8;
+        const bf16* bp = Bt + (size_t)(col0 + r) * K + wk * kper + quad * 8;
+        for (int k0 = 0; k0 < kper; k0 += 128) {
+            bf16x8 af[4][2], bq[4][2];
+#pragma unroll
+            for (int s = 0; s < 4; ++s)
+#pragma unroll
+                for (int i = 0; i < 2; ++i) { af[s][i] = *(const bf16x8*)(ap + (size_t)i * 16 * K + k0 + s * 32); bq[s][i] = *(const bf16x8*)(bp + (size_t)i * 16 * K + k0 + s * 32); }
+#pragma unroll
+            for (int s = 0; s < 4; ++s)
+#pragma unroll
+                for (int mi = 0; mi < 2; ++mi)
+#pragma unroll
+                    for (int ni = 0; ni < 2; ++ni) acc[mi][ni] = mfma16(bq[s][ni], af[s][mi], acc[mi][ni]);
+        }
+        if (KS > 1) {
+            if (wk > 0) {
+#pragma unroll
+                for (int mi = 0; mi < 2; ++mi)
+#pragma unroll
+                    for (int ni = 0; ni < 2; ++ni) red[(((wk - 1) * (WM * WN) + wmn) * 4 + mi * 2 + ni) * 64 + lane] = acc[mi][ni];
+            }
+            __syncthreads();
+            if (wk == 0) {
+#pragma unroll
+                for (int k2 = 1; k2 < KS; ++k2)
+#pragma unroll
+                    for (int mi = 0; mi < 2; ++mi)
+#pragma unroll
+                        for (int ni = 0; ni < 2; ++ni) acc[mi][ni] += red[(((k2 - 1) * (WM * WN) + wmn) * 4 + mi * 2 + ni) * 64 + lane];
+            }
+        }
+        if (wk == 0) E(acc, row0, col0, r, quad);
+        if (KS > 1) __syncthreads();
+    }
+}
+struct SEpiZ { bf16* Z; float* ks; float* vs;
+    __device__ __forceinline__ void operator()(const f32x4 (&acc)[2][2], int row0, int col0, int r, int quad) const {
+#pragma unroll
+        for (int mi = 0; mi < 2; ++mi)
+#pragma unroll
+            for (int ni = 0; ni < 2; ++ni) { const int row = row0 + 16 * mi + r, col = col0 + 16 * ni + 4 * quad; const f32x4 v = acc[mi][ni];
+                u32x2 w; w.x = cvt_pk_bf16(v[0], v[1]); w.y = cvt_pk_bf16(v[2], v[3]); *(u32x2*)(Z + (size_t)(MP + row) * NZ + col) = w;
+                if (col >= ZSK && col < ZSK + 256) *(f32x4*)(ks + (size_t)row * 256 + (col - ZSK)) = v;
+                if (col >= ZSV && col < ZSV + 256) *(f32x4*)(vs + (size_t)row * 256 + (col - ZSV)) = v; }
+    }
+};
+struct SEpiT { const bf16* X; float* T;
+    __device__ __forceinline__ void operator()(const f32x4 (&acc)[2][2], int row0, int col0, int r, int quad) const {
+#pragma unroll
+        for (int mi = 0; mi < 2; ++mi)
+#pragma unroll
+            for (int ni = 0; ni < 2; ++ni) { const size_t off = (size_t)(MP + row0 + 16 * mi + r) * DM + col0 + 16 * ni + 4 * quad; const u32x2 xw = *(const u32x2*)(X + off); f32x4 v = acc[mi][ni];
+                v[0] += ALPHA * bf_lo(xw.x); v[1] += ALPHA * bf_hi(xw.x); v[2] += ALPHA * bf_lo(xw.y); v[3] += ALPHA * bf_hi(xw.y); *(f32x4*)(T + off) = v; }
+    }
+};
+struct SEpiH { bf16* H;
+    __device__ __forceinline__ void operator()(const f32x4 (&acc)[2][2], int row0, int col0, int r, int quad) const {
+#pragma unroll
+        for (int mi = 0; mi < 2; ++mi)
+#pragma unroll
+            for (int ni = 0; ni < 2; ++ni) { f32x4 v = acc[mi][ni];
+#pragma unroll
+                for (int e = 0; e < 4; ++e) { const float a = v[e] > 0.f ? v[e] : 0.f; v[e] = a * a; }
+                u32x2 w; w.x = cvt_pk_bf16(v[0], v[1]); w.y = cvt_pk_bf16(v[2], v[3]); *(u32x2*)(H + (size_t)(MP + row0 + 16 * mi + r) * FF + col0 + 16 * ni + 4 * quad) = w; }
+    }
+};
+
+#define GAS __attribute__((address_space(1)))
+#define XB_TMO      128
+#define XB_XCNT(j)  (256  + 64 * (j))
+#define XB_XSUB(j)  (1280 + 64 * (j))
+#define XB_XGEN(j)  (2304 + 64 * (j))
+#define XB_TOP      3328
+#define XB_TOPGEN   3392
+#define XCD_BAR_WORDS 3456
+#define XB_SPIN_CAP (1u << 18)
+
+__device__ __forceinline__ unsigned xb_ld(unsigned* p)              { return __hip_atomic_load(p, __ATOMIC_RELAXED, __HIP_MEMORY_SCOPE_AGENT); }
+__device__ __forceinline__ unsigned xb_add(unsigned* p, unsigned v) { return __hip_atomic_fetch_add(p, v, __ATOMIC_RELAXED, __HIP_MEMORY_SCOPE_AGENT); }
+__device__ __forceinline__ unsigned xb_xcc_id() { return (unsigned)__builtin_amdgcn_s_getreg((3 << 11) | 20) & 0xFu; }
+#define XB_SPIN(cond, bar) do { unsigned _sp = 0; while (cond) { __builtin_amdgcn_s_sleep(1); \
+    if ((++_sp & 255u) == 0u) { if (xb_ld(&(bar)[XB_TMO])) break; if (_sp > XB_SPIN_CAP) { atomicAdd(&(bar)[XB_TMO], 1u); break; } } } } while (0)
+
+struct XcdBarrier {
+    unsigned* bar; unsigned x;
+    volatile LAS unsigned* st;
+};
+
+__device__ __forceinline__ XcdBarrier xcd_barrier_post(unsigned* bar, volatile LAS unsigned* st) {
+    XcdBarrier b; b.bar = bar; b.x = xb_xcc_id(); b.st = st;
+    if (threadIdx.x == 0) (void)xb_add(&bar[XB_XCNT(b.x)], 1u);
+    return b;
+}
+__device__ __forceinline__ void xcd_barrier_complete(unsigned* bar, unsigned x, unsigned& nloc, unsigned& nx) {
+    const unsigned G = gridDim.x * gridDim.y * gridDim.z;
+    unsigned sum, cnt, mine, sp = 0u;
+    for (;;) {
+        sum = 0u; cnt = 0u; mine = 0u;
+#pragma unroll
+        for (unsigned j = 0; j < 16; ++j) { const unsigned c = xb_ld(&bar[XB_XCNT(j)]); sum += c; cnt += (c > 0u) ? 1u : 0u; mine = (j == x) ? c : mine; }
+        if (sum == G) break;
+        __builtin_amdgcn_s_sleep(1);
+        if ((++sp & 255u) == 0u) { if (xb_ld(&bar[XB_TMO])) break; if (sp > XB_SPIN_CAP) { atomicAdd(&bar[XB_TMO], 1u); break; } }
+    }
+    nloc = mine > 0u ? mine : 1u; nx = cnt > 0u ? cnt : 1u;
+}
+
+__device__ __forceinline__ void xcd_barrier(const XcdBarrier& b) {
+    asm volatile("s_waitcnt vmcnt(0)" ::: "memory");
+    __syncthreads();
+    if (threadIdx.x == 0) {
+        unsigned* bar = b.bar;
+        __builtin_amdgcn_s_waitcnt(0);
+        unsigned nloc = b.st[0], nx = b.st[1];
+        if (nloc == 0u) { xcd_barrier_complete(bar, b.x, nloc, nx); b.st[0] = nloc; b.st[1] = nx; }
+        const unsigned old = xb_add(&bar[XB_XSUB(b.x)], 1u);
+        const unsigned gen = old / nloc;
+        if (old + 1u == (gen + 1u) * nloc) {
+            __builtin_amdgcn_fence(__ATOMIC_RELEASE, "agent");
+            asm volatile("s_waitcnt vmcnt(0)" ::: "memory");
+            const unsigned og = xb_add(&bar[XB_TOP], 1u);
+            const unsigned tg = og / nx;
+            if (og + 1u == (tg + 1u) * nx) xb_add(&bar[XB_TOPGEN], 1u);
+            else XB_SPIN(xb_ld(&bar[XB_TOPGEN]) == tg, bar);
+            __builtin_amdgcn_fence(__ATOMIC_ACQUIRE, "agent");
+            xb_add(&bar[XB_XGEN(b.x)], 1u);
+            asm volatile("s_waitcnt vmcnt(0)" ::: "memory");
+        } else {
+            XB_SPIN(xb_ld(&bar[XB_XGEN(b.x)]) == gen, bar);
+            __builtin_amdgcn_fence(__ATOMIC_ACQUIRE, "agent");
+            asm volatile("s_waitcnt vmcnt(0)" ::: "memory");
+        }
+    }
+    __syncthreads();
+}
+
 __device__ __forceinline__ void phase_gemm_in(LAS unsigned char* lds, int l) {
     CArgs A = get_args(); const int G = gridDim.x, bx = blockIdx.x;
-    pg8::Gemm g{(const bf16*)(A->ws + WS_X), (const bf16*)(A->ws + WS_W + (size_t)l * W_LAYER), MT, NZ, DM}; pg8::StaticOrder S; S.init(MT, NZ, G, bx);
+    pg8::Gemm g{(const bf16*)(A->ws + WS_X), (const bf16*)(A->ws + WS_W + (size_t)l * W_LAYER), MP, NZ, DM}; pg8::StaticOrder S; S.init(MP, NZ, G, bx);
     pg8::EpiZ E{(bf16*)(A->ws + WS_Z), A->out, l};
     pg8::gemm_phase<pg8::EpiZ, pg8::StaticOrder, true, true>(lds, g, S, E);
+    SEpiZ SE{(bf16*)(A->ws + WS_Z), A->out + O_KS + (size_t)l * MS * 256, A->out + O_VS + (size_t)l * MS * 256};
+    small_gemm<64, 128, 1, SEpiZ>(lds, g.A + (size_t)MP * DM, g.Bt, NZ, DM, SE);
 }
 __device__ __forceinline__ void phase_gemm_out(LAS unsigned char* lds, int l) {
     CArgs A = get_args(); const int G = gridDim.x, bx = blockIdx.x;
-    pg8::Gemm g{(const bf16*)(A->ws + WS_MIX), (const bf16*)(A->ws + WS_W + (size_t)l * W_LAYER + WOFF_OUT), MT, DM, DM}; pg8::StaticOrder S; S.init(MT, DM, G, bx);
+    pg8::Gemm g{(const bf16*)(A->ws + WS_MIX), (const bf16*)(A->ws + WS_W + (size_t)l * W_LAYER + WOFF_OUT), MP, DM, DM}; pg8::StaticOrder S; S.init(MP, DM, G, bx);
     pg8::EpiT E{(const bf16*)(A->ws + WS_X), A->out + O_Y};
     pg8::gemm_phase<pg8::EpiT, pg8::StaticOrder, true, true>(lds, g, S, E);
+    SEpiT SE{E.X, E.T};
+    small_gemm<32, 64, 4, SEpiT>(lds, g.A + (size_t)MP * DM, g.Bt, DM, DM, SE);
 }
 __device__ __forceinline__ void phase_gemm_up(LAS unsigned char* lds, int l) {
     CArgs A = get_args(); const int G = gridDim.x, bx = blockIdx.x;
-    pg8::Gemm g{(const bf16*)(A->ws + WS_X), (const bf16*)(A->ws + WS_W + (size_t)l * W_LAYER + WOFF_UP), MT, FF, DM}; pg8::StaticOrder S; S.init(MT, FF, G, bx);
+    pg8::Gemm g{(const bf16*)(A->ws + WS_X), (const bf16*)(A->ws + WS_W + (size_t)l * W_LAYER + WOFF_UP), MP, FF, DM}; pg8::StaticOrder S; S.init(MP, FF, G, bx);
     pg8::EpiH E{(bf16*)(A->ws + WS_H)};
     pg8::gemm_phase<pg8::EpiH, pg8::StaticOrder, true, true>(lds, g, S, E);
+    SEpiH SE{E.Hp};
+    small_gemm<64, 128, 1, SEpiH>(lds, g.A + (size_t)MP * DM, g.Bt, FF, DM, SE);
 }
 __device__ __forceinline__ void phase_gemm_down(LAS unsigned char* lds, int l) {
     CArgs A = get_args(); const int G = gridDim.x, bx = blockIdx.x;
-    pg8::Gemm g{(const bf16*)(A->ws + WS_H), (const bf16*)(A->ws + WS_W + (size_t)l * W_LAYER + WOFF_DOWN), MT, DM, FF}; pg8::StaticOrder S; S.init(MT, DM, G, bx);
+    pg8::Gemm g{(const bf16*)(A->ws + WS_H), (const bf16*)(A->ws + WS_W + (size_t)l * W_LAYER + WOFF_DOWN), MP, DM, FF}; pg8::StaticOrder S; S.init(MP, DM, G, bx);
     pg8::EpiT E{(const bf16*)(A->ws + WS_X), A->out + O_Y};
     pg8::gemm_phase<pg8::EpiT, pg8::StaticOrder, true, true>(lds, g, S, E);
+    SEpiT SE{E.X, E.T};
+    small_gemm<32, 64, 4, SEpiT>(lds, g.A + (size_t)MP * FF, g.Bt, DM, FF, SE);
 }
 __device__ __forceinline__ void gt_rows(int gt, size_t& rowbase, int& h) {
     if (gt < 2048) { const int bh = gt >> 8, c = gt & 255; h = bh & 3; rowbase = (size_t)(bh >> 2) * SEQ + (size_t)c * 64; } else { const int s = gt - 2048; h = s & 3; rowbase = (size_t)MP + (size_t)(s >> 2) * 64; }
@@ -579,62 +776,55 @@
         else { const int s = u - 1024; sb_attn_unit(lds, Z, ck, cv, MIX, 1, s >> 2, s & 3, 0); }
     }
     const float* Wg = A->w_gate_up + (size_t)l * 16 * 256; const float* bg = A->b_gate + (size_t)l * 256; const float* gn = A->gla_norm_g + (size_t)l * 512;
-    float* U = (float*)(A->ws + WS_U); bf16* Sb = (bf16*)(A->ws + WS_S); float* Dd = (float*)(A->ws + WS_D);
-    for (int gt = bx; gt < NGT; gt += G) { size_t rowbase; int h; gt_rows(gt, rowbase, h); gla_unit(lds, 0, Z, Wg, bg, gn, U, Sb, Dd, MIX, rowbase, h, gt); }
+    float* U = (float*)(A->ws + WS_U); bf16* Sb = (bf16*)(A->ws + WS_S); float* Dd = (float*)(A->ws + WS_D); const float* GL = (const float*)(A->ws + WS_GLOW);
+    for (int gt = bx; gt < NGT; gt += G) { size_t rowbase; int h; gt_rows(gt, rowbase, h); gla_unit(lds, 0, Z, GL, Wg, bg, gn, U, Sb, Dd, MIX, rowbase, h, gt); }
     conv_phase(A, l, bx * NTHR + otid(), G * NTHR);
 }
 __device__ __forceinline__ void phase_gla_out(LAS unsigned char* lds, int l) {
     CArgs A = get_args(); const int G = gridDim.x, bx = blockIdx.x;
     const bf16* Z = (const bf16*)(A->ws + WS_Z); bf16* MIX = (bf16*)(A->ws + WS_MIX);
     const float* Wg = A->w_gate_up + (size_t)l * 16 * 256; const float* bg = A->b_gate + (size_t)l * 256; const float* gn = A->gla_norm_g + (size_t)l * 512;
-    float* U = (float*)(A->ws + WS_U); bf16* Sb = (bf16*)(A->ws + WS_S); float* Dd = (float*)(A->ws + WS_D);
-    for (int gt = bx; gt < NGT; gt += G) { size_t rowbase; int h; gt_rows(gt, rowbase, h); gla_unit(lds, 1, Z, Wg, bg, gn, U, Sb, Dd, MIX, rowbase, h, gt); }
-}
-__device__ __forceinline__ void phase_ln(int l, int which) {
+    float* U = (float*)(A->ws + WS_U); bf16* Sb = (bf16*)(A->ws + WS_S); float* Dd = (float*)(A->ws + WS_D); const float* GL = (const float*)(A->ws + WS_GLOW);
+    for (int gt = bx; gt < NGT; gt += G) { size_t rowbase; int h; gt_rows(gt, rowbase, h); gla_unit(lds, 1, Z, GL, Wg, bg, gn, U, Sb, Dd, MIX, rowbase, h, gt); }
+}
+__device__ __forceinline__ void phase_ln(LAS unsigned char* lds, int l, int which) {
     CArgs A = get_args(); const int tid = otid(); const int G = gridDim.x, bx = blockIdx.x, lane = tid & 63, wave = tid >> 6;
     const int gw = bx * NWAVES + wave, ngw = G * NWAVES;
-    float* T = A->out + O_Y; bf16* X = (bf16*)(A->ws + WS_X);
+    float* T = A->out + O_Y; bf16* X = (bf16*)(A->ws + WS_X); float* GL = (float*)(A->ws + WS_GLOW); LAS float* Wl = (LAS float*)lds;
     const float* g = (which ? A->ln2_g : A->ln1_g) + (size_t)l * DM; const float* b = (which ? A->ln2_b : A->ln1_b) + (size_t)l * DM;
-    const bool last = which && (l == DEPTH - 1);
-    for (int m = gw; m < MT; m += ngw) ln_row(T + (size_t)m * DM, g, b, last ? nullptr : X + (size_t)m * DM, last ? T + (size_t)m * DM : nullptr, lane);
-}
-
+    const bool last = which && (l == DEPTH - 1), wantg = which && !last;
+    if (wantg) { stage_wglow(A->w_in + (size_t)(l + 1) * DM * NIN, Wl, tid); __syncthreads(); }
+    for (int m = gw; m < MT; m += ngw) ln_row(T + (size_t)m * DM, g, b, last ? nullptr : X + (size_t)m * DM, last ? T + (size_t)m * DM : nullptr, wantg ? GL + (size_t)m * 16 : nullptr, Wl, lane);
+}
+
+constexpr int MISC_OFF = 131072 + 320;
 __global__ void __launch_bounds__(NTHR, 2) hymba_fwd(Args Aunused) {
     extern __shared__ __attribute__((aligned(16))) unsigned char lds_raw[];
     LAS unsigned char* lds = (LAS unsigned char*)lds_raw;
     cg::grid_group grid = cg::this_grid();
+    volatile LAS unsigned* MISC = (volatile LAS unsigned*)(lds + MISC_OFF);
+    unsigned* barw;
+    { CArgs A = get_args(); unsigned* ctl = (unsigned*)A->ws; barw = ctl + 4096;
+      if (threadIdx.x < 32) MISC[threadIdx.x] = 0u;
+      if (blockIdx.x == 0) for (int i = threadIdx.x; i < 8192; i += NTHR) __hip_atomic_store(ctl + i, 0u, __ATOMIC_RELAXED, __HIP_MEMORY_SCOPE_AGENT); }
+    __syncthreads();
+    grid.sync();
+    XcdBarrier bar = xcd_barrier_post(barw, MISC + 8);
+#define GSYNC() xcd_barrier(bar)
     { CArgs A = get_args(); const int tid = otid(), wave = tid >> 6; p0_prologue(A, lds, blockIdx.x * NWAVES + wave, gridDim.x * NWAVES, wave, tid & 63); }
-    grid.sync();
+    GSYNC();
     for (int l = 0; l < DEPTH; ++l) {
-#ifndef NO_GZ
-        phase_gemm_in(lds, l);
-#endif
-        grid.sync();
-#ifndef NO_MIXL
-        phase_mix_local(lds, l);
-#endif
-        grid.sync();
-        { CArgs A = get_args(); gla_scan(A, l, blockIdx.x * NTHR + otid(), gridDim.x * NTHR); }
-        grid.sync();
-#ifndef NO_GLAO
-        phase_gla_out(lds, l);
-#endif
-        grid.sync();
-#ifndef NO_GT
-        phase_gemm_out(lds, l);
-#endif
-        grid.sync();
-        phase_ln(l, 0);             grid.sync();
-#ifndef NO_GH
-        phase_gemm_up(lds, l);
-#endif
-        grid.sync();
-#ifndef NO_GT
-        phase_gemm_down(lds, l);
-#endif
-        grid.sync();
-        phase_ln(l, 1);
-        if (l + 1 < DEPTH) grid.sync();
+        phase_gemm_in(lds, l);      GSYNC();
+        phase_mix_local(lds, l);    GSYNC();
+        { CArgs A = get_args(); gla_scan(A, l, blockIdx.x, gridDim.x, otid()); }
+        GSYNC();
+        phase_gla_out(lds, l);      GSYNC();
+        phase_gemm_out(lds, l);     GSYNC();
+        phase_ln(lds, l, 0);        GSYNC();
+        phase_gemm_up(lds, l);      GSYNC();
+        phase_gemm_down(lds, l);    GSYNC();
+        phase_ln(lds, l, 1);
+        if (l + 1 < DEPTH) GSYNC();
     }
 }
 
```

New measurement: 2.873 ms. 1.18x faster.
